# Performance work log

Measured on AMD Instinct MI355X. Metric: run time of the kernel, lower is better.

Reference implementation:

```python
"""One inference step of a hybrid decoder built from parallel head groups (Hymba-style).

Each layer computes h = RMSNorm(x). One combined input projection of h is split into three head groups that all read the same h:
  A) stick-breaking attention: 8 heads x 128, per-head QK RMS-norm, no positional encoding, strictly causal. The logit is z = q.k/sqrt(d) + b_h (learned per-head bias), beta = sigmoid(z), and A[t,s] = beta[t,s] * prod_{s<j<t}(1-beta[t,j]), evaluated in log space with a reverse cumulative sum.
  B) Mamba-2 SSD: 8 heads x 64, 2 B/C groups, state 128, causal depthwise conv (width 4) on x/B/C, chunked exact causal scan, D skip, SiLU(z) gate and gated RMSNorm.
  C) memory cross-attention: 4 heads x 128, softmax over 256 memory tokens, QK-norm.
Branches A and C are multiplied by SiLU gates of their own width; branch B uses its native z gate. The branch outputs are concatenated (1024 + 512 + 512 = 2048) and passed through one output projection, which is added to the residual stream.

Inputs:
  x_prompt (BATCH, SEQ, D_MODEL), x_sample (DEC_BATCH, DEC_SEQ, D_MODEL)
  cache_sb_k, cache_sb_v (DEPTH, N_POOL, PAGE_SIZE, 8, 128)  paged stick-breaking K/V
  state_ssm  (DEPTH, DEC_BATCH, 8, 64, 128)  SSD recurrent state
  state_conv (DEPTH, DEC_BATCH, 3, 1024)     last 3 pre-conv x/B/C rows
  cache_mem_k, cache_mem_v (DEPTH, DEC_BATCH, 256, 4, 128)  memory K/V
  page_table (DEC_BATCH, PAST_LEN // PAGE_SIZE) int32
  mem_prompt (BATCH, 256, D_MODEL), followed by the per-layer weights (leading DEPTH axis)
Outputs (tuple):
  y_prompt (BATCH, SEQ, D_MODEL), y_sample (DEC_BATCH, DEC_SEQ, D_MODEL),
  prompt_sb_k, prompt_sb_v (DEPTH, BATCH, SEQ, 8, 128),
  prompt_ssm (DEPTH, BATCH, 8, 64, 128), prompt_conv (DEPTH, BATCH, 3, 1024),
  prompt_mem_k, prompt_mem_v (DEPTH, BATCH, 256, 4, 128),
  sample_sb_k, sample_sb_v (DEPTH, DEC_BATCH, DEC_SEQ, 8, 128),
  sample_ssm (DEPTH, DEC_BATCH, 8, 64, 128), sample_conv (DEPTH, DEC_BATCH, 3, 1024)
"""
import math
import jax, jax.numpy as jnp
from jax import lax

D_MODEL = 2048
BATCH = 4
SEQ = 2048
DEPTH = 1
DEC_BATCH = 8
DEC_SEQ = 8
PAST_LEN = 16384
PAGE_SIZE = 128

SB_HEADS = 8
SB_HEAD_DIM = 128
SB_WIDTH = SB_HEADS * SB_HEAD_DIM
SB_BIAS_HI = -1.0
SB_BIAS_LO = -10.0
SSD_HEADS = 8
SSD_HEAD_DIM = 64
SSD_WIDTH = SSD_HEADS * SSD_HEAD_DIM
SSD_GROUPS = 2
SSD_STATE = 128
CONV_WIDTH = 4
SSD_CHUNK = 128
XBC_WIDTH = SSD_WIDTH + 2 * SSD_GROUPS * SSD_STATE
MEM_TOKENS = 256
MEM_HEADS = 4
MEM_HEAD_DIM = 128
MEM_WIDTH = MEM_HEADS * MEM_HEAD_DIM
MIX_WIDTH = SB_WIDTH + SSD_WIDTH + MEM_WIDTH
Q_BLOCK = 128
EPS = 1e-6
IN_WIDTHS = (SB_WIDTH, SB_WIDTH, SB_WIDTH, SB_WIDTH, SSD_WIDTH, XBC_WIDTH, SSD_HEADS, MEM_WIDTH, MEM_WIDTH)
IN_WIDTH = 4 * SB_WIDTH + SSD_WIDTH + XBC_WIDTH + SSD_HEADS + 2 * MEM_WIDTH


def rmsnorm(x, w):
    x32 = x.astype(jnp.float32)
    y = x32 * lax.rsqrt(jnp.mean(x32 * x32, axis=-1, keepdims=True) + EPS)
    return (y * w.astype(jnp.float32)).astype(x.dtype)


def split_projection(proj):
    offsets, acc = [], 0
    for w in IN_WIDTHS[:-1]:
        acc += w
        offsets.append(acc)
    return jnp.split(proj, offsets, axis=-1)


def memory_kv(mem, mem_norm_w, w_mem_kv, mem_k_norm):
    b, m, _ = mem.shape
    k, v = jnp.split(rmsnorm(mem, mem_norm_w) @ w_mem_kv, 2, axis=-1)
    k = rmsnorm(k.reshape(b, m, MEM_HEADS, MEM_HEAD_DIM), mem_k_norm)
    return k, v.reshape(b, m, MEM_HEADS, MEM_HEAD_DIM)


def stick_breaking_attend(q, k, v, sb_bias, q_pos, k_pos):
    z = jnp.einsum('bqhd,bkhd->bhqk', q, k).astype(jnp.float32) * (SB_HEAD_DIM ** -0.5)
    z = z + sb_bias.astype(jnp.float32)[None, :, None, None]
    mask = (k_pos[None, :] < q_pos[:, None])[None, None]
    log_fail = jnp.where(mask, jax.nn.log_sigmoid(-z), 0.0)
    log_between = lax.cumsum(log_fail, axis=3, reverse=True) - log_fail
    w = jnp.where(mask, jnp.exp(jax.nn.log_sigmoid(z) + log_between), 0.0)
    return jnp.einsum('bhqk,bkhd->bqhd', w.astype(v.dtype), v)


def stick_breaking_prompt(q, k, v, sb_bias):
    b, s, h, d = q.shape
    nb = s // Q_BLOCK
    q_blocks = jnp.moveaxis(q.reshape(b, nb, Q_BLOCK, h, d), 1, 0)
    pos = jnp.arange(s, dtype=jnp.int32)
    out = lax.map(lambda blk: stick_breaking_attend(blk[0], k, v, sb_bias, blk[1], pos),
                  (q_blocks, pos.reshape(nb, Q_BLOCK)))
    return jnp.moveaxis(out, 0, 1).reshape(b, s, h, d)


def causal_conv(xbc, prefix, conv_w, conv_b):
    length = xbc.shape[1]
    xp = jnp.concatenate([prefix.astype(xbc.dtype), xbc], axis=1)
    out = conv_b + sum(xp[:, j:j + length] * conv_w[j] for j in range(CONV_WIDTH))
    return jax.nn.silu(out), xp[:, -(CONV_WIDTH - 1):]


def ssd_scan(x, dt, a, b_in, c_in, h0, d_skip):
    f32 = jnp.float32
    bsz, length = x.shape[:2]
    chunk = min(SSD_CHUNK, length)
    n_chunks = -(-length // chunk)
    pad = n_chunks * chunk - length
    r = SSD_HEADS // SSD_GROUPS

    def prep(arr):
        arr = arr.astype(f32)
        if pad:
            arr = jnp.pad(arr, [(0, 0), (0, pad)] + [(0, 0)] * (arr.ndim - 2))
        return arr.reshape((bsz, n_chunks, chunk) + arr.shape[2:])

    xc = prep(x).reshape(bsz, n_chunks, chunk, SSD_GROUPS, r, SSD_HEAD_DIM)
    dtc = prep(dt).reshape(bsz, n_chunks, chunk, SSD_GROUPS, r)
    bc, cc = prep(b_in), prep(c_in)
    cs = jnp.cumsum(dtc * a.reshape(SSD_GROUPS, r), axis=2)
    xdt = xc * dtc[..., None]
    causal = jnp.tril(jnp.ones((chunk, chunk), bool))[:, :, None, None]
    seg = cs[:, :, :, None] - cs[:, :, None, :]
    decay = jnp.exp(jnp.where(causal, seg, -jnp.inf))
    cb = jnp.einsum('bclgn,bcsgn->bclsg', cc, bc)
    y_diag = jnp.einsum('bclsg,bclsgr,bcsgrp->bclgrp', cb, decay, xdt)
    to_end = jnp.exp(cs[:, :, -1:] - cs)
    states = jnp.einsum('bclgn,bclgr,bclgrp->bcgrpn', bc, to_end, xdt)
    chunk_decay = jnp.exp(cs[:, :, -1])

    def step(h, inp):
        st, dec = inp
        return h * dec[..., None, None] + st, h

    h_init = h0.astype(f32).reshape(bsz, SSD_GROUPS, r, SSD_HEAD_DIM, SSD_STATE)
    h_final, h_prev = lax.scan(step, h_init, (jnp.moveaxis(states, 1, 0), jnp.moveaxis(chunk_decay, 1, 0)))
    h_prev = jnp.moveaxis(h_prev, 0, 1)
    y_off = jnp.einsum('bclgn,bcgrpn,bclgr->bclgrp', cc, h_prev, jnp.exp(cs))
    y = y_diag + y_off + xc * d_skip.astype(f32).reshape(SSD_GROUPS, r)[:, :, None]
    y = y.reshape(bsz, n_chunks * chunk, SSD_HEADS, SSD_HEAD_DIM)[:, :length]
    return y, h_final.reshape(bsz, SSD_HEADS, SSD_HEAD_DIM, SSD_STATE)


def mixer_layer(x, past_k, past_v, conv_prefix, ssm_init, mem_k, mem_v, norm_w, w_in,
                sb_q_norm, sb_k_norm, sb_bias, conv_w, conv_b, dt_bias, a_log, d_skip, ssd_norm_w,
                mem_q_norm, w_out):
    b, t, _ = x.shape
    q, k, v, g_sb, z, xbc, dt_raw, q_mem, g_mem = split_projection(rmsnorm(x, norm_w) @ w_in)
    q = rmsnorm(q.reshape(b, t, SB_HEADS, SB_HEAD_DIM), sb_q_norm)
    k = rmsnorm(k.reshape(b, t, SB_HEADS, SB_HEAD_DIM), sb_k_norm)
    v = v.reshape(b, t, SB_HEADS, SB_HEAD_DIM)
    if past_k is None:
        sb = stick_breaking_prompt(q, k, v, sb_bias)
    else:
        past = past_k.shape[1]
        k_all = jnp.concatenate([past_k.astype(k.dtype), k], axis=1)
        v_all = jnp.concatenate([past_v.astype(v.dtype), v], axis=1)
        sb = stick_breaking_attend(q, k_all, v_all, sb_bias, past + jnp.arange(t, dtype=jnp.int32),
                                   jnp.arange(past + t, dtype=jnp.int32))
    sb = sb.reshape(b, t, SB_WIDTH) * jax.nn.silu(g_sb)
    xbc_act, conv_new = causal_conv(xbc, conv_prefix, conv_w, conv_b)
    xs, bm, cm = jnp.split(xbc_act, [SSD_WIDTH, SSD_WIDTH + SSD_GROUPS * SSD_STATE], axis=-1)
    dt = jax.nn.softplus(dt_raw.astype(jnp.float32) + dt_bias.astype(jnp.float32))
    a = -jnp.exp(a_log.astype(jnp.float32))
    y, ssm_new = ssd_scan(xs.reshape(b, t, SSD_HEADS, SSD_HEAD_DIM), dt, a,
                          bm.reshape(b, t, SSD_GROUPS, SSD_STATE), cm.reshape(b, t, SSD_GROUPS, SSD_STATE),
                          ssm_init, d_skip)
    ssd = rmsnorm(y.reshape(b, t, SSD_WIDTH) * jax.nn.silu(z.astype(jnp.float32)), ssd_norm_w).astype(x.dtype)
    qm = rmsnorm(q_mem.reshape(b, t, MEM_HEADS, MEM_HEAD_DIM), mem_q_norm)
    s = jnp.einsum('bqhd,bmhd->bhqm', qm, mem_k).astype(jnp.float32) * (MEM_HEAD_DIM ** -0.5)
    p = jax.nn.softmax(s, axis=-1)
    mo = jnp.einsum('bhqm,bmhd->bqhd', p.astype(mem_v.dtype), mem_v).reshape(b, t, MEM_WIDTH) * jax.nn.silu(g_mem)
    mix = jnp.concatenate([sb, ssd, mo.astype(x.dtype)], axis=-1)
    return x + mix @ w_out, k, v, conv_new, ssm_new


def setup_inputs(seed: int = 0) -> dict:
    key = jax.random.key(seed)
    ks = jax.random.split(key, 32)
    f32 = jnp.float32
    n_pages = PAST_LEN // PAGE_SIZE
    n_pool = (5 * DEC_BATCH * n_pages + 3) // 4

    def nrm(k, shape, scale=1.0):
        return scale * jax.random.normal(k, shape, f32)

    def gain(k, shape):
        return 1.0 + 0.02 * jax.random.normal(k, shape, f32)

    dt0 = jnp.exp(jax.random.uniform(ks[20], (DEPTH, SSD_HEADS), f32, math.log(1e-3), math.log(1e-1)))
    page_table = jax.random.permutation(ks[9], n_pool)[:DEC_BATCH * n_pages]
    sb_bias = jnp.linspace(SB_BIAS_HI, SB_BIAS_LO, SB_HEADS, dtype=f32)[None] + nrm(ks[25], (DEPTH, SB_HEADS), 0.1)
    return {
        'x_prompt': nrm(ks[0], (BATCH, SEQ, D_MODEL)),
        'x_sample': nrm(ks[1], (DEC_BATCH, DEC_SEQ, D_MODEL)),
        'cache_sb_k': nrm(ks[2], (DEPTH, n_pool, PAGE_SIZE, SB_HEADS, SB_HEAD_DIM)),
        'cache_sb_v': nrm(ks[3], (DEPTH, n_pool, PAGE_SIZE, SB_HEADS, SB_HEAD_DIM)),
        'state_ssm': nrm(ks[4], (DEPTH, DEC_BATCH, SSD_HEADS, SSD_HEAD_DIM, SSD_STATE), 0.1),
        'state_conv': nrm(ks[5], (DEPTH, DEC_BATCH, CONV_WIDTH - 1, XBC_WIDTH)),
        'cache_mem_k': nrm(ks[6], (DEPTH, DEC_BATCH, MEM_TOKENS, MEM_HEADS, MEM_HEAD_DIM)),
        'cache_mem_v': nrm(ks[7], (DEPTH, DEC_BATCH, MEM_TOKENS, MEM_HEADS, MEM_HEAD_DIM)),
        'page_table': page_table.reshape(DEC_BATCH, n_pages).astype(jnp.int32),
        'mem_prompt': nrm(ks[8], (BATCH, MEM_TOKENS, D_MODEL)),
        'norm_w': gain(ks[10], (DEPTH, D_MODEL)),
        'w_in': nrm(ks[11], (DEPTH, D_MODEL, IN_WIDTH), D_MODEL ** -0.5),
        'sb_q_norm': gain(ks[12], (DEPTH, SB_HEAD_DIM)),
        'sb_k_norm': gain(ks[13], (DEPTH, SB_HEAD_DIM)),
        'sb_bias': sb_bias,
        'conv_w': nrm(ks[14], (DEPTH, CONV_WIDTH, XBC_WIDTH), CONV_WIDTH ** -0.5),
        'conv_b': nrm(ks[15], (DEPTH, XBC_WIDTH), 0.01),
        'dt_bias': dt0 + jnp.log(-jnp.expm1(-dt0)),
        'a_log': jnp.log(jax.random.uniform(ks[16], (DEPTH, SSD_HEADS), f32, 1.0, 16.0)),
        'd_skip': 1.0 + 0.1 * jax.random.normal(ks[17], (DEPTH, SSD_HEADS), f32),
        'ssd_norm_w': gain(ks[18], (DEPTH, SSD_WIDTH)),
        'mem_norm_w': gain(ks[19], (DEPTH, D_MODEL)),
        'w_mem_kv': nrm(ks[21], (DEPTH, D_MODEL, 2 * MEM_WIDTH), D_MODEL ** -0.5),
        'mem_q_norm': gain(ks[22], (DEPTH, MEM_HEAD_DIM)),
        'mem_k_norm': gain(ks[23], (DEPTH, MEM_HEAD_DIM)),
        'w_out': nrm(ks[24], (DEPTH, MIX_WIDTH, D_MODEL), MIX_WIDTH ** -0.5),
    }


def reference(x_prompt, x_sample, cache_sb_k, cache_sb_v, state_ssm, state_conv, cache_mem_k,
              cache_mem_v, page_table, mem_prompt, norm_w, w_in, sb_q_norm, sb_k_norm, sb_bias,
              conv_w, conv_b, dt_bias, a_log, d_skip, ssd_norm_w, mem_norm_w, w_mem_kv, mem_q_norm,
              mem_k_norm, w_out):
    n_seq = page_table.shape[0]
    yp, ys = x_prompt, x_sample
    pk, pv, pssm, pconv, pmk, pmv = [], [], [], [], [], []
    sk, sv, sssm, sconv = [], [], [], []
    for layer in range(DEPTH):
        mk, mv = memory_kv(mem_prompt, mem_norm_w[layer], w_mem_kv[layer], mem_k_norm[layer])
        zero_conv = jnp.zeros((yp.shape[0], CONV_WIDTH - 1, XBC_WIDTH), yp.dtype)
        zero_ssm = jnp.zeros((yp.shape[0], SSD_HEADS, SSD_HEAD_DIM, SSD_STATE), jnp.float32)
        yp, k_new, v_new, conv_new, ssm_new = mixer_layer(
            yp, None, None, zero_conv, zero_ssm, mk, mv, norm_w[layer], w_in[layer],
            sb_q_norm[layer], sb_k_norm[layer], sb_bias[layer], conv_w[layer], conv_b[layer],
            dt_bias[layer], a_log[layer], d_skip[layer], ssd_norm_w[layer], mem_q_norm[layer],
            w_out[layer])
        pk.append(k_new); pv.append(v_new); pssm.append(ssm_new); pconv.append(conv_new)
        pmk.append(mk); pmv.append(mv)
        past_k = cache_sb_k[layer][page_table].reshape(n_seq, -1, SB_HEADS, SB_HEAD_DIM)
        past_v = cache_sb_v[layer][page_table].reshape(n_seq, -1, SB_HEADS, SB_HEAD_DIM)
        ys, k_new, v_new, conv_new, ssm_new = mixer_layer(
            ys, past_k, past_v, state_conv[layer], state_ssm[layer], cache_mem_k[layer],
            cache_mem_v[layer], norm_w[layer], w_in[layer], sb_q_norm[layer], sb_k_norm[layer],
            sb_bias[layer], conv_w[layer], conv_b[layer], dt_bias[layer], a_log[layer],
            d_skip[layer], ssd_norm_w[layer], mem_q_norm[layer], w_out[layer])
        sk.append(k_new); sv.append(v_new); sssm.append(ssm_new); sconv.append(conv_new)
    return (yp, ys, jnp.stack(pk), jnp.stack(pv), jnp.stack(pssm), jnp.stack(pconv),
            jnp.stack(pmk), jnp.stack(pmv), jnp.stack(sk), jnp.stack(sv), jnp.stack(sssm),
            jnp.stack(sconv))
```

## Files before the change

### kernel.hip

```cpp
#include <hip/hip_runtime.h>
#include <cstdio>
#include <cstdint>

#ifndef MK_N_LAUNCHES
#define MK_N_LAUNCHES 1
#endif

constexpr int DM = 2048, NBATCH = 4, SEQ = 2048, MP = NBATCH * SEQ;
constexpr int DSEQ = 8, DTOK = 8, MS = DSEQ * DTOK;
constexpr int MVALID = MP + MS, MROWS = 8448;
constexpr int NIN = 6664, NPAD = 6912;
constexpr int MEMT = 256, MMEM = NBATCH * MEMT;
constexpr int NPAGES = 128, PAGE = 128, PAST = NPAGES * PAGE;
constexpr float EPS = 1e-6f;
constexpr float LOG2E = 1.4426950408889634f;
constexpr float QSCALE = 0.08838834764831845f * LOG2E;

constexpr size_t O_YP = 0, O_YS = 16777216, O_PK = 16908288, O_PV = 25296896, O_PSSM = 33685504, O_PCONV = 33947648,
                 O_PMK = 33959936, O_PMV = 34484224, O_SK = 35008512, O_SV = 35074048, O_SSSM = 35139584, O_SCONV = 35663872;

constexpr size_t MiB = 1u << 20;
constexpr size_t WS_CTL = 0, CTL_BYTES = 1 * MiB;
constexpr size_t WS_WIN = 2 * MiB;
constexpr size_t WS_WM = 32 * MiB;
constexpr size_t WS_WOUT = 38 * MiB;
constexpr size_t WS_H = 48 * MiB;
constexpr size_t WS_HM = 84 * MiB;
constexpr size_t WS_PROJ = 90 * MiB;
constexpr int PC_Q = 0, PC_K = 1024, PC_V = 2048, PC_GSB = 3072, PC_Z = 4096, PC_XBC = 4608, PC_MQ = 5632, PC_GM = 6144;
constexpr size_t WS_DT = 210 * MiB;
constexpr size_t WS_MKN = 211 * MiB;
constexpr size_t WS_MVB = 213 * MiB;
constexpr size_t WS_CMK = 215 * MiB;
constexpr size_t WS_CMV = 218 * MiB;
constexpr size_t WS_SSQ = 221 * MiB;
constexpr size_t WS_FPART = 222 * MiB;
constexpr size_t WS_MIX = 224 * MiB;
constexpr size_t WS_YZ = 260 * MiB;
constexpr size_t WS_OPART = 280 * MiB;
constexpr size_t WS_END = 316 * MiB;

constexpr int CW_BAR = 4096;
constexpr int CW_QUEUE = 64;

constexpr int LDS_BYTES = 163840;
constexpr int RING_BYTES = 131072;
constexpr int LDS_CTLW = LDS_BYTES - 256;

#define LAS __attribute__((address_space(3)))
typedef unsigned short bf16_t;
typedef short bf16x8 __attribute__((ext_vector_type(8)));
typedef short s16x4 __attribute__((ext_vector_type(4)));
typedef float f32x2 __attribute__((ext_vector_type(2)));
typedef float f32x4 __attribute__((ext_vector_type(4)));
typedef float f32x16 __attribute__((ext_vector_type(16)));
typedef unsigned u32x2 __attribute__((ext_vector_type(2)));
typedef unsigned u32x4 __attribute__((ext_vector_type(4)));

__device__ __forceinline__ unsigned cvtpk(float lo, float hi) { unsigned r; asm volatile("v_cvt_pk_bf16_f32 %0, %1, %2" : "=v"(r) : "v"(lo), "v"(hi)); return r; }
__device__ __forceinline__ float bf_lo(unsigned w) { return __uint_as_float(w << 16); }
__device__ __forceinline__ float bf_hi(unsigned w) { return __uint_as_float(w & 0xffff0000u); }
__device__ __forceinline__ float bf2f(bf16_t b) { return __uint_as_float(((unsigned)b) << 16); }
__device__ __forceinline__ bf16_t f2bf(float f) { return (bf16_t)(cvtpk(f, 0.f) & 0xffffu); }
__device__ __forceinline__ float wave_sum(float v) {
#pragma unroll
    for (int o = 1; o < 64; o <<= 1) v += __shfl_xor(v, o);
    return v;
}
__device__ __forceinline__ float fast_exp2(float x) { return __builtin_amdgcn_exp2f(x); }
__device__ __forceinline__ float fast_rcp(float x) { return __builtin_amdgcn_rcpf(x); }
__device__ __forceinline__ float silu_f(float x) { return x * fast_rcp(1.f + fast_exp2(-x * LOG2E)); }

#define XB_TMO      128
#define XB_XCNT(j)  (256  + 64 * (j))
#define XB_XSUB(j)  (1280 + 64 * (j))
#define XB_XGEN(j)  (2304 + 64 * (j))
#define XB_TOP      3328
#define XB_TOPGEN   3392
#define XCD_BAR_WORDS 3456
#define XB_SPIN_CAP (1u << 18)

__device__ __forceinline__ unsigned xb_ld(unsigned* p)              { return __hip_atomic_load(p, __ATOMIC_RELAXED, __HIP_MEMORY_SCOPE_AGENT); }
__device__ __forceinline__ unsigned xb_add(unsigned* p, unsigned v) { return __hip_atomic_fetch_add(p, v, __ATOMIC_RELAXED, __HIP_MEMORY_SCOPE_AGENT); }
__device__ __forceinline__ unsigned xb_xcc_id() { return (unsigned)__builtin_amdgcn_s_getreg((3 << 11) | 20) & 0xFu; }
#define XB_SPIN(cond, bar) do { unsigned _sp = 0; while (cond) { __builtin_amdgcn_s_sleep(1); \
    if ((++_sp & 255u) == 0u) { if (xb_ld(&(bar)[XB_TMO])) break; if (_sp > XB_SPIN_CAP) { atomicAdd(&(bar)[XB_TMO], 1u); break; } } } } while (0)

struct XcdBarrier { unsigned* bar; unsigned x; volatile LAS unsigned* st; };

__device__ __forceinline__ XcdBarrier xcd_barrier_post(unsigned* bar, volatile LAS unsigned* st) {
    XcdBarrier b; b.bar = bar; b.x = xb_xcc_id(); b.st = st;
    if (threadIdx.x == 0) (void)xb_add(&bar[XB_XCNT(b.x)], 1u);
    return b;
}
__device__ __forceinline__ void xcd_barrier_complete(unsigned* bar, unsigned x, unsigned& nloc, unsigned& nx) {
    const unsigned G = gridDim.x * gridDim.y * gridDim.z;
    unsigned sum, cnt, mine, sp = 0u;
    for (;;) {
        sum = 0u; cnt = 0u; mine = 0u;
#pragma unroll
        for (unsigned j = 0; j < 16; ++j) { const unsigned c = xb_ld(&bar[XB_XCNT(j)]); sum += c; cnt += (c > 0u) ? 1u : 0u; mine = (j == x) ? c : mine; }
        if (sum == G) break;
        __builtin_amdgcn_s_sleep(1);
        if ((++sp & 255u) == 0u) { if (xb_ld(&bar[XB_TMO])) break; if (sp > XB_SPIN_CAP) { atomicAdd(&bar[XB_TMO], 1u); break; } }
    }
    nloc = mine > 0u ? mine : 1u; nx = cnt > 0u ? cnt : 1u;
}
__device__ __forceinline__ void xcd_barrier(const XcdBarrier& b) {
    asm volatile("s_waitcnt vmcnt(0)" ::: "memory");
    __syncthreads();
    if (threadIdx.x == 0) {
        unsigned* bar = b.bar;
        __builtin_amdgcn_s_waitcnt(0);
        unsigned nloc = b.st[0], nx = b.st[1];
        if (nloc == 0u) { xcd_barrier_complete(bar, b.x, nloc, nx); b.st[0] = nloc; b.st[1] = nx; }
        const unsigned old = xb_add(&bar[XB_XSUB(b.x)], 1u);
        const unsigned gen = old / nloc;
        if (old + 1u == (gen + 1u) * nloc) {
            __builtin_amdgcn_fence(__ATOMIC_RELEASE, "agent");
            asm volatile("s_waitcnt vmcnt(0)" ::: "memory");
            const unsigned og = xb_add(&bar[XB_TOP], 1u);
            const unsigned tg = og / nx;
            if (og + 1u == (tg + 1u) * nx) xb_add(&bar[XB_TOPGEN], 1u);
            else XB_SPIN(xb_ld(&bar[XB_TOPGEN]) == tg, bar);
            __builtin_amdgcn_fence(__ATOMIC_ACQUIRE, "agent");
            xb_add(&bar[XB_XGEN(b.x)], 1u);
            asm volatile("s_waitcnt vmcnt(0)" ::: "memory");
        } else {
            XB_SPIN(xb_ld(&bar[XB_XGEN(b.x)]) == gen, bar);
            __builtin_amdgcn_fence(__ATOMIC_ACQUIRE, "agent");
            asm volatile("s_waitcnt vmcnt(0)" ::: "memory");
        }
    }
    __syncthreads();
}

namespace pg8 {
constexpr int BM = 256, BK = 64, HALF = 128, HTB = HALF * BK * 2, STAGE_BYTES = 8 * HTB, NXCD = 8, WGM = 8;
__host__ __device__ __forceinline__ int lds_byte(int r, int c) { const int st = (r >> 4) * 2 + (c >> 5), rr = r & 15, cc = c & 31, ob = rr * 64 + cc * 2; return st * 1024 + (ob ^ (((ob >> 9) & 1) << 5)); }
__host__ __device__ __forceinline__ void stage_rc(int b, int& R, int& C) { const int st = b / 1024, sb = b % 1024, swz = sb ^ (((sb >> 9) & 1) << 5); R = (st >> 1) * 16 + swz / 64; C = (st & 1) * 32 + (swz % 64) / 2; }

struct Unit { int pm, pn, sel; };
struct Gemm { const bf16_t* A0; const bf16_t* B0; const bf16_t* A1; const bf16_t* B1; int K; };

struct Order {
    int nM, nN, nwg, n1M, n1N, G, c;
    __device__ void init(int nM_, int nN_, int n1M_, int n1N_, int G_, int c_) { nM = nM_; nN = nN_; nwg = nM * nN; n1M = n1M_; n1N = n1N_; G = G_; c = c_; }
    __device__ bool next(int i, Unit& u) const {
        const long L = (long)i * G + c;
        if (L >= nwg + n1M * n1N) return false;
        if (L >= nwg) { const int r = (int)L - nwg; u.pm = r / n1N; u.pn = r % n1N; u.sel = 1; return true; }
        int wgid = (int)L; { const int q = nwg / NXCD, r = nwg % NXCD, xcd = wgid % NXCD, off = wgid / NXCD; wgid = (xcd < r ? xcd * (q + 1) : r * (q + 1) + (xcd - r) * q) + off; }
        const int nig = WGM * nN, gid = wgid / nig, fm = gid * WGM, gsz = (nM - fm) < WGM ? (nM - fm) : WGM;
        u.pm = fm + ((wgid % nig) % gsz); u.pn = (wgid % nig) / gsz; u.sel = 0; return true;
    }
};

template <class Epi>
__device__ __forceinline__ void gemm_phase(LAS unsigned char* lds, const Gemm g, const Order& S, const Epi& E) {
    const int tid = threadIdx.x, wid = __builtin_amdgcn_readfirstlane(tid >> 6), lane = tid & 63, wr = wid >> 2, wc = wid & 3, fr = lane & 15, fq = lane >> 4;
    const int K = g.K, nt = K / BK;
    unsigned voffA[2];
#pragma unroll
    for (int i = 0; i < 2; ++i) { int R, C; stage_rc(tid * 16 + i * 8192, R, C); voffA[i] = (unsigned)(R * K + C) * 2u; }
    const size_t kstep = (size_t)(BK * 2);
    const size_t hstep = (size_t)HALF * K * 2;
    const size_t tstep = 2 * hstep;
    const unsigned ldsw = (unsigned)wid * 1024u;
    const int aoff = lds_byte(wr * 64 + fr, fq * 8), boff = lds_byte(wc * 32 + fr, fq * 8);
#define PG8_SA(b, h) (((b) * 2 + (h)) * HTB)
#define PG8_SB(b, h) ((4 + (b) * 2 + (h)) * HTB)
#define PG8_STAGE(bufoff, gbase) do { _Pragma("unroll") for (int _i = 0; _i < 2; ++_i) \
        __builtin_amdgcn_global_load_lds((const unsigned*)((const char*)(gbase) + voffA[_i]), (LAS unsigned*)(lds + (bufoff) + ldsw + _i * 8192), 16, 0, 0); } while (0)
#define PG8_LDA(dst, b, h) do { _Pragma("unroll") for (int m = 0; m < 4; ++m) _Pragma("unroll") for (int k = 0; k < 2; ++k) dst[m][k] = *(const LAS bf16x8*)(lds + PG8_SA(b, h) + aoff + m * 2048 + k * 1024); } while (0)
#define PG8_LDB(dst, b, h) do { _Pragma("unroll") for (int n = 0; n < 2; ++n) _Pragma("unroll") for (int k = 0; k < 2; ++k) dst[n][k] = *(const LAS bf16x8*)(lds + PG8_SB(b, h) + boff + n * 2048 + k * 1024); } while (0)
#define PG8_MMA(ai, bj, At, Bt) do { __builtin_amdgcn_s_setprio(1); _Pragma("unroll") for (int m = 0; m < 4; ++m) _Pragma("unroll") for (int n = 0; n < 2; ++n) _Pragma("unroll") for (int k = 0; k < 2; ++k) \
        acc[ai][bj][m][n] = __builtin_amdgcn_mfma_f32_16x16x32_bf16(Bt[n][k], At[m][k], acc[ai][bj][m][n], 0, 0, 0); __builtin_amdgcn_s_setprio(0); } while (0)
#define PG8_WAIT_V(n) asm volatile("s_waitcnt vmcnt(" #n ")" ::: "memory")
#define PG8_WAIT_L(n) asm volatile("s_waitcnt lgkmcnt(" #n ")" ::: "memory")
#define PG8_BAR __builtin_amdgcn_s_barrier()
#define PG8_SCHED __builtin_amdgcn_sched_barrier(0)
    Unit cur, nxt; int ui = 0;
    if (!S.next(0, cur)) return;
    f32x4 acc[2][2][4][2];
#pragma unroll
    for (int a = 0; a < 2; ++a)
#pragma unroll
        for (int b = 0; b < 2; ++b)
#pragma unroll
            for (int m = 0; m < 4; ++m)
#pragma unroll
                for (int n = 0; n < 2; ++n) acc[a][b][m][n] = (f32x4){0.f, 0.f, 0.f, 0.f};
    bf16x8 At[4][2], B0[2][2], B1[2][2];
    const char* cA = (const char*)(cur.sel ? g.A1 : g.A0) + (size_t)cur.pm * tstep; const char* cB = (const char*)(cur.sel ? g.B1 : g.B0) + (size_t)cur.pn * tstep;
    PG8_STAGE(PG8_SB(0, 0), cB); PG8_STAGE(PG8_SB(0, 1), cB + hstep); PG8_STAGE(PG8_SA(0, 0), cA); PG8_STAGE(PG8_SA(0, 1), cA + hstep);
    if (wr == 1) PG8_BAR;
    PG8_WAIT_V(2); PG8_BAR;
    PG8_STAGE(PG8_SB(1, 0), cB + kstep); PG8_STAGE(PG8_SA(1, 0), cA + kstep); PG8_STAGE(PG8_SB(1, 1), cB + hstep + kstep);
    PG8_WAIT_V(6); PG8_BAR;
    for (;;) {
        const bool has_next = S.next(ui + 1, nxt);
        const char* nA = has_next ? (const char*)(nxt.sel ? g.A1 : g.A0) + (size_t)nxt.pm * tstep : cA; const char* nB = has_next ? (const char*)(nxt.sel ? g.B1 : g.B0) + (size_t)nxt.pn * tstep : cB;
        for (int t = 0; t < nt; t += 2) {
            const bool last = (t == nt - 2);
            const char* a1 = cA + (size_t)(t + 1) * kstep;
            const char* a2 = last ? nA : cA + (size_t)(t + 2) * kstep; const char* b2 = last ? nB : cB + (size_t)(t + 2) * kstep;
            const char* a3 = a2 + kstep; const char* b3 = b2 + kstep;
            PG8_LDB(B0, 0, 0); PG8_LDB(B1, 0, 1); PG8_SCHED; PG8_LDA(At, 0, 0); PG8_STAGE(PG8_SA(1, 1), a1 + hstep);
            PG8_WAIT_V(8); PG8_WAIT_L(0); PG8_BAR; PG8_MMA(0, 0, At, B0); PG8_MMA(0, 1, At, B1); PG8_BAR; PG8_SCHED;
            PG8_LDA(At, 0, 1); PG8_STAGE(PG8_SB(0, 0), b2); PG8_STAGE(PG8_SB(0, 1), b2 + hstep); PG8_STAGE(PG8_SA(0, 0), a2);
            PG8_WAIT_V(8); PG8_WAIT_L(0); PG8_BAR; PG8_MMA(1, 0, At, B0); PG8_MMA(1, 1, At, B1); PG8_BAR; PG8_SCHED;
            PG8_LDB(B0, 1, 0); PG8_LDB(B1, 1, 1); PG8_SCHED; PG8_LDA(At, 1, 0); PG8_STAGE(PG8_SA(0, 1), a2 + hstep);
            PG8_WAIT_V(8); PG8_WAIT_L(0); PG8_BAR; PG8_MMA(0, 0, At, B0); PG8_MMA(0, 1, At, B1); PG8_BAR; PG8_SCHED;
            PG8_LDA(At, 1, 1); PG8_STAGE(PG8_SB(1, 0), b3); PG8_STAGE(PG8_SB(1, 1), b3 + hstep); PG8_STAGE(PG8_SA(1, 0), a3);
            PG8_WAIT_V(8); PG8_WAIT_L(0); PG8_BAR; PG8_MMA(1, 0, At, B0); PG8_MMA(1, 1, At, B1); PG8_BAR; PG8_SCHED;
        }
        if (wr == 0) PG8_BAR;
        E(acc, cur, wr, wc, fr, fq);
        if (!has_next) break;
#pragma unroll
        for (int a = 0; a < 2; ++a)
#pragma unroll
            for (int b = 0; b < 2; ++b)
#pragma unroll
                for (int m = 0; m < 4; ++m)
#pragma unroll
                    for (int n = 0; n < 2; ++n) acc[a][b][m][n] = (f32x4){0.f, 0.f, 0.f, 0.f};
        cur = nxt; cA = nA; cB = nB; ++ui;
        if (wr == 1) PG8_BAR;
    }
    PG8_WAIT_V(0);
    PG8_BAR;
#undef PG8_SA
#undef PG8_SB
#undef PG8_STAGE
#undef PG8_LDA
#undef PG8_LDB
#undef PG8_MMA
#undef PG8_WAIT_V
#undef PG8_WAIT_L
#undef PG8_BAR
#undef PG8_SCHED
}
typedef f32x4 Acc[2][2][4][2];
__device__ __forceinline__ void store_f32(const Acc& acc, float* base, int ld, int rl0, int cl0, int valid) {
#pragma unroll
    for (int ai = 0; ai < 2; ++ai)
#pragma unroll
        for (int m = 0; m < 4; ++m) { const int row = rl0 + ai * HALF + m * 16; if (row < valid) { float* rp = base + (size_t)row * ld + cl0;
#pragma unroll
            for (int bj = 0; bj < 2; ++bj)
#pragma unroll
                for (int n = 0; n < 2; ++n) *(f32x4*)(rp + bj * HALF + n * 16) = acc[ai][bj][m][n]; } }
}
__device__ __forceinline__ void store_bf16(const Acc& acc, bf16_t* base, int ld, int rl0, int cl0) {
#pragma unroll
    for (int ai = 0; ai < 2; ++ai)
#pragma unroll
        for (int m = 0; m < 4; ++m) { const int row = rl0 + ai * HALF + m * 16; bf16_t* rp = base + (size_t)row * ld + cl0;
#pragma unroll
            for (int bj = 0; bj < 2; ++bj)
#pragma unroll
                for (int n = 0; n < 2; ++n) { const f32x4 a = acc[ai][bj][m][n]; u32x2 w; w.x = cvtpk(a[0], a[1]); w.y = cvtpk(a[2], a[3]); *(u32x2*)(rp + bj * HALF + n * 16) = w; } }
}
}

struct Params {
    const float* in[26];
    float* out;
    unsigned char* ws;
    int ph_lo, ph_hi;
};
enum { I_XP = 0, I_XS, I_CK, I_CV, I_SSM, I_SCONV, I_CMK, I_CMV, I_PT, I_MEM, I_NORMW, I_WIN, I_QNORM, I_KNORM, I_SBBIAS, I_CONVW, I_CONVB, I_DTBIAS, I_ALOG, I_DSKIP,
       I_SSDNW, I_MEMNW, I_WMEM, I_MQNORM, I_MKNORM, I_WOUT };

template <int MAP>
__device__ __forceinline__ void p0_transpose_item(const float* W, int K, int Nsrc, int N, bf16_t* WT, LAS float* scr, int item, int lane) {
    const int nblk = N / 32, kb = item / nblk, nb = item % nblk, k0 = 64 * kb, n0 = 32 * nb;
    const int nd = n0 + (lane & 31);
    int ns = nd; bool ok = true;
    if (MAP == 1) { if (nd < 5632) ns = nd; else if (nd < 6656) ns = nd + 8; else if (nd < 6664) ns = nd - 1024; else { ns = 0; ok = false; } }
#pragma unroll 8
    for (int i = 0; i < 32; ++i) { const int kk = 2 * i + (lane >> 5); scr[kk * 33 + (lane & 31)] = ok ? W[(size_t)(k0 + kk) * Nsrc + ns] : 0.f; }
    asm volatile("s_waitcnt lgkmcnt(0)" ::: "memory");
    const int c = lane & 7;
#pragma unroll
    for (int j = 0; j < 4; ++j) { const int n = (lane >> 3) + 8 * j; const LAS float* s = scr + (8 * c) * 33 + n;
        u32x4 o; o.x = cvtpk(s[0 * 33], s[1 * 33]); o.y = cvtpk(s[2 * 33], s[3 * 33]); o.z = cvtpk(s[4 * 33], s[5 * 33]); o.w = cvtpk(s[6 * 33], s[7 * 33]);
        *(u32x4*)(WT + (size_t)(n0 + n) * K + k0 + 8 * c) = o; }
    asm volatile("s_waitcnt lgkmcnt(0)" ::: "memory");
}
__device__ __forceinline__ void rms_row_to_bf16(const float* xrow, const float* gain, bf16_t* orow, int lane) {
    const f32x4* xr = (const f32x4*)xrow + lane; const f32x4* gr = (const f32x4*)gain + lane;
    f32x4 v[8]; float s = 0.f;
#pragma unroll
    for (int j = 0; j < 8; ++j) { v[j] = xr[64 * j]; s += (v[j].x * v[j].x + v[j].y * v[j].y) + (v[j].z * v[j].z + v[j].w * v[j].w); }
    const float rs = 1.f / sqrtf(wave_sum(s) * (1.f / DM) + EPS);
    u32x2* o8 = (u32x2*)orow + lane;
#pragma unroll
    for (int j = 0; j < 8; ++j) { const f32x4 g = gr[64 * j]; u32x2 w; w.x = cvtpk(v[j].x * rs * g.x, v[j].y * rs * g.y); w.y = cvtpk(v[j].z * rs * g.z, v[j].w * rs * g.w); o8[64 * j] = w; }
}
__device__ __forceinline__ void phase0(const Params& p, LAS unsigned char* lds, int vcu, int G) {
    const int tid = threadIdx.x, lane = tid & 63, wave = __builtin_amdgcn_readfirstlane(tid >> 6);
    LAS float* scr = (LAS float*)(lds + wave * 16384);
    const int gw = vcu * 8 + wave, NGW = G * 8;
    bf16_t* WinT = (bf16_t*)(p.ws + WS_WIN); bf16_t* WmT = (bf16_t*)(p.ws + WS_WM); bf16_t* WoutT = (bf16_t*)(p.ws + WS_WOUT);
    constexpr int I_IN = (DM / 64) * (NPAD / 32), I_M = (DM / 64) * (1024 / 32), I_O = (DM / 64) * (DM / 32);
    for (int it = gw; it < I_IN + I_M + I_O; it += NGW) {
        int r = it;
        if (r < I_IN) { p0_transpose_item<1>(p.in[I_WIN], DM, NIN, NPAD, WinT, scr, r, lane); continue; } r -= I_IN;
        if (r < I_M) { p0_transpose_item<0>(p.in[I_WMEM], DM, 1024, 1024, WmT, scr, r, lane); continue; } r -= I_M;
        p0_transpose_item<0>(p.in[I_WOUT], DM, DM, DM, WoutT, scr, r, lane);
    }
    bf16_t* H = (bf16_t*)(p.ws + WS_H); bf16_t* HM = (bf16_t*)(p.ws + WS_HM);
    for (int m = gw; m < MVALID + MMEM; m += NGW) {
        if (m < MP) rms_row_to_bf16(p.in[I_XP] + (size_t)m * DM, p.in[I_NORMW], H + (size_t)m * DM, lane);
        else if (m < MVALID) rms_row_to_bf16(p.in[I_XS] + (size_t)(m - MP) * DM, p.in[I_NORMW], H + (size_t)m * DM, lane);
        else rms_row_to_bf16(p.in[I_MEM] + (size_t)(m - MVALID) * DM, p.in[I_MEMNW], HM + (size_t)(m - MVALID) * DM, lane);
    }
    const int gt = vcu * 512 + tid, NGT = G * 512;
    u32x4* cmk = (u32x4*)(p.ws + WS_CMK); u32x4* cmv = (u32x4*)(p.ws + WS_CMV);
    constexpr int N8 = DSEQ * MEMT * 512 / 8;
    for (int i = gt; i < 2 * N8; i += NGT) { const bool isk = i < N8; const int j = isk ? i : i - N8; const f32x4* s = (const f32x4*)(isk ? p.in[I_CMK] : p.in[I_CMV]) + 2 * (size_t)j;
        const f32x4 a = s[0], b = s[1]; u32x4 o; o.x = cvtpk(a.x, a.y); o.y = cvtpk(a.z, a.w); o.z = cvtpk(b.x, b.y); o.w = cvtpk(b.z, b.w); (isk ? cmk : cmv)[j] = o; }
}

struct Epi1 {
    bf16_t* PROJ; float* DT; float* out;
    __device__ __forceinline__ void operator()(const pg8::Acc& acc, const pg8::Unit& u, int wr, int wc, int fr, int fq) const {
        int rl0 = wr * 64 + fr, cl0 = wc * 32 + 4 * fq;
        asm volatile("" : "+v"(rl0), "+v"(cl0));
        const int pn = u.pn; const size_t r0 = (size_t)u.pm * 256;
        float* fbase = nullptr; int fld = 1024, valid = 256;
        if (u.sel == 1) { fbase = out + (pn < 2 ? O_PMK : O_PMV) + r0 * 512 + (pn & 1) * 256; fld = 512; }
        else if (pn >= 4 && pn < 12) {
            if (u.pm < 32) fbase = out + (pn < 8 ? O_PK : O_PV) + r0 * 1024 + (pn & 3) * 256;
            else { fbase = out + (pn < 8 ? O_SK : O_SV) + (pn & 3) * 256; valid = MS; } }
        if (fbase) pg8::store_f32(acc, fbase, fld, rl0, cl0, valid);
        if (u.sel == 0) {
            pg8::store_bf16(acc, PROJ + r0 * NPAD + pn * 256, NPAD, rl0, cl0);
            if (pn == 26 && wc == 0 && fq < 2) {
#pragma unroll
                for (int ai = 0; ai < 2; ++ai)
#pragma unroll
                    for (int m = 0; m < 4; ++m) { const int row = rl0 + ai * 128 + m * 16; *(f32x4*)(DT + (r0 + row) * 8 + 4 * fq) = acc[ai][0][m][0]; } }
        }
    }
};

__device__ __forceinline__ float group16_sum(float v) { v += __shfl_xor(v, 1); v += __shfl_xor(v, 2); v += __shfl_xor(v, 4); v += __shfl_xor(v, 8); return v; }
__device__ __forceinline__ void phase2(const Params& p, int vcu, int G) {
    const int tid = threadIdx.x, lane = tid & 63, wave = __builtin_amdgcn_readfirstlane(tid >> 6);
    const int gw = vcu * 8 + wave, NGW = G * 8;
    const int sub = lane & 15, grp = lane >> 4;
    bf16_t* PROJ = (bf16_t*)(p.ws + WS_PROJ);
    bf16_t* MKn = (bf16_t*)(p.ws + WS_MKN); bf16_t* MVb = (bf16_t*)(p.ws + WS_MVB);
    f32x4 gq[2], gk[2], gmq[2], gmk[2];
#pragma unroll
    for (int j = 0; j < 2; ++j) { gq[j] = *(const f32x4*)(p.in[I_QNORM] + sub * 8 + 4 * j) * QSCALE; gk[j] = *(const f32x4*)(p.in[I_KNORM] + sub * 8 + 4 * j);
                                  gmq[j] = *(const f32x4*)(p.in[I_MQNORM] + sub * 8 + 4 * j) * QSCALE; gmk[j] = *(const f32x4*)(p.in[I_MKNORM] + sub * 8 + 4 * j); }
    for (int row = gw; row < MVALID + MMEM; row += NGW) {
        if (row < MVALID) {
#pragma unroll
            for (int ps = 0; ps < 2; ++ps) { u32x4* qp = (u32x4*)(PROJ + (size_t)row * NPAD + PC_Q + (ps * 4 + grp) * 128 + sub * 8); const u32x4 w = *qp;
                float v[8] = {bf_lo(w.x), bf_hi(w.x), bf_lo(w.y), bf_hi(w.y), bf_lo(w.z), bf_hi(w.z), bf_lo(w.w), bf_hi(w.w)}; float s = 0.f;
#pragma unroll
                for (int k = 0; k < 8; ++k) s += v[k] * v[k];
                const float rs = 1.f / sqrtf(group16_sum(s) * (1.f / 128.f) + EPS);
                u32x4 o; o.x = cvtpk(v[0] * rs * gq[0].x, v[1] * rs * gq[0].y); o.y = cvtpk(v[2] * rs * gq[0].z, v[3] * rs * gq[0].w); o.z = cvtpk(v[4] * rs * gq[1].x, v[5] * rs * gq[1].y); o.w = cvtpk(v[6] * rs * gq[1].z, v[7] * rs * gq[1].w);
                *qp = o; }
            { u32x4* qp = (u32x4*)(PROJ + (size_t)row * NPAD + PC_MQ + grp * 128 + sub * 8); const u32x4 w = *qp;
                float v[8] = {bf_lo(w.x), bf_hi(w.x), bf_lo(w.y), bf_hi(w.y), bf_lo(w.z), bf_hi(w.z), bf_lo(w.w), bf_hi(w.w)}; float s = 0.f;
#pragma unroll
                for (int k = 0; k < 8; ++k) s += v[k] * v[k];
                const float rs = 1.f / sqrtf(group16_sum(s) * (1.f / 128.f) + EPS);
                u32x4 o; o.x = cvtpk(v[0] * rs * gmq[0].x, v[1] * rs * gmq[0].y); o.y = cvtpk(v[2] * rs * gmq[0].z, v[3] * rs * gmq[0].w); o.z = cvtpk(v[4] * rs * gmq[1].x, v[5] * rs * gmq[1].y); o.w = cvtpk(v[6] * rs * gmq[1].z, v[7] * rs * gmq[1].w);
                *qp = o; }
            float* krow = (row < MP) ? p.out + O_PK + (size_t)row * 1024 : p.out + O_SK + (size_t)(row - MP) * 1024;
#pragma unroll
            for (int ps = 0; ps < 2; ++ps) { f32x4* kp = (f32x4*)(krow + (ps * 4 + grp) * 128 + sub * 8); f32x4 a = kp[0], b = kp[1];
                float s = (a.x * a.x + a.y * a.y) + (a.z * a.z + a.w * a.w) + (b.x * b.x + b.y * b.y) + (b.z * b.z + b.w * b.w);
                const float rs = 1.f / sqrtf(group16_sum(s) * (1.f / 128.f) + EPS);
                a = a * rs * gk[0]; b = b * rs * gk[1]; kp[0] = a; kp[1] = b;
                u32x4 o; o.x = cvtpk(a.x, a.y); o.y = cvtpk(a.z, a.w); o.z = cvtpk(b.x, b.y); o.w = cvtpk(b.z, b.w);
                *(u32x4*)(PROJ + (size_t)row * NPAD + PC_K + (ps * 4 + grp) * 128 + sub * 8) = o; }
        } else {
            const int mr = row - MVALID;
            { f32x4* kp = (f32x4*)(p.out + O_PMK + (size_t)mr * 512 + grp * 128 + sub * 8); f32x4 a = kp[0], b = kp[1];
                float s = (a.x * a.x + a.y * a.y) + (a.z * a.z + a.w * a.w) + (b.x * b.x + b.y * b.y) + (b.z * b.z + b.w * b.w);
                const float rs = 1.f / sqrtf(group16_sum(s) * (1.f / 128.f) + EPS);
                a = a * rs * gmk[0]; b = b * rs * gmk[1]; kp[0] = a; kp[1] = b;
                u32x4 o; o.x = cvtpk(a.x, a.y); o.y = cvtpk(a.z, a.w); o.z = cvtpk(b.x, b.y); o.w = cvtpk(b.z, b.w);
                *(u32x4*)(MKn + (size_t)mr * 512 + grp * 128 + sub * 8) = o; }
            { const f32x4* vp = (const f32x4*)(p.out + O_PMV + (size_t)mr * 512 + grp * 128 + sub * 8); const f32x4 a = vp[0], b = vp[1];
                u32x4 o; o.x = cvtpk(a.x, a.y); o.y = cvtpk(a.z, a.w); o.z = cvtpk(b.x, b.y); o.w = cvtpk(b.z, b.w);
                *(u32x4*)(MVb + (size_t)mr * 512 + grp * 128 + sub * 8) = o; }
        }
    }
    const bf16_t* XBC = (const bf16_t*)(p.ws + WS_PROJ) + PC_XBC;
    const int gt = vcu * 512 + tid, NGT = G * 512;
    for (int i = gt; i < (NBATCH + DSEQ) * 3 * 1024; i += NGT) {
        const int c = i & 1023, j = (i >> 10) % 3, s = i / 3072;
        if (s < NBATCH) p.out[O_PCONV + (size_t)i] = bf2f(XBC[(size_t)(s * SEQ + SEQ - 3 + j) * NPAD + c]);
        else p.out[O_SCONV + (size_t)(i - NBATCH * 3072)] = bf2f(XBC[(size_t)(MP + (s - NBATCH) * DTOK + DTOK - 3 + j) * NPAD + c]);
    }
}

#define KSWZ(row, colB) ((row) * 256 + ((colB) ^ (((row) & 7) << 4)))
#define SBAR() __builtin_amdgcn_sched_barrier(0)
__device__ __forceinline__ int crow(int r, int hi) { return (r & 3) + 8 * (r >> 2) + 4 * hi; }
__device__ __forceinline__ int v_st(int k, int c) { const int kk = (k & ~0xC) | ((k & 4) << 1) | ((k & 8) >> 1); return ((kk >> 3) * 4 + (c >> 5)) * 512 + ((kk & 7) * 32 + (c & 31)) * 2; }
__device__ __forceinline__ int v_rd_base(int lane) { return ((lane & 3) << 3) | (((lane >> 2) & 3) << 6) | (((lane >> 4) & 1) << 5) | (((lane >> 5) & 1) << 8); }
constexpr int v_rd_off(int d0, int ks, int half) { return d0 * 512 + ks * 4096 + half * 2048; }
template <int OFF> __device__ __forceinline__ s16x4 tr_read(int vb) {
    s16x4 r; asm volatile("ds_read_b64_tr_b16 %0, %1 offset:%2" : "=&v"(r) : "v"(vb), "i"(OFF) : "memory"); return r;
}
#define PKV(L, H) (bf16x8){L[0], L[1], L[2], L[3], H[0], H[1], H[2], H[3]}
template <int D0, int KS0> __device__ __forceinline__ void pv_one(f32x16& od, int vb, const bf16x8* pa) {
    const s16x4 l0 = tr_read<v_rd_off(D0, KS0, 0)>(vb), h0 = tr_read<v_rd_off(D0, KS0, 1)>(vb), l1 = tr_read<v_rd_off(D0, KS0 + 1, 0)>(vb), h1 = tr_read<v_rd_off(D0, KS0 + 1, 1)>(vb);
    asm volatile("s_waitcnt lgkmcnt(0)" ::: "memory"); SBAR();
    od = __builtin_amdgcn_mfma_f32_32x32x16_bf16(pa[0], PKV(l0, h0), od, 0, 0, 0);
    od = __builtin_amdgcn_mfma_f32_32x32x16_bf16(pa[1], PKV(l1, h1), od, 0, 0, 0);
}
template <int KS0> __device__ __forceinline__ void pv_blk(f32x16* o, int vb, const bf16x8* pa) {
    pv_one<0, KS0>(o[0], vb, pa); pv_one<1, KS0>(o[1], vb, pa); pv_one<2, KS0>(o[2], vb, pa); pv_one<3, KS0>(o[3], vb, pa);
}
__device__ __forceinline__ void pack_p(const f32x16& P, bf16x8& out0, bf16x8& out1) {
#define PK4(BASE, OUT) do { unsigned a0 = cvtpk(P[BASE + 0], P[BASE + 1]), a1 = cvtpk(P[BASE + 2], P[BASE + 3]);   \
    unsigned b0 = cvtpk(P[BASE + 4], P[BASE + 5]), b1 = cvtpk(P[BASE + 6], P[BASE + 7]);                              \
    auto r0 = __builtin_amdgcn_permlane32_swap(a0, b0, false, false); auto r1 = __builtin_amdgcn_permlane32_swap(a1, b1, false, false); \
    u32x4 w = {r0[0], r1[0], r0[1], r1[1]}; OUT = *reinterpret_cast<bf16x8*>(&w); } while (0)
    PK4(0, out0); PK4(8, out1);
#undef PK4
}
template <int NB, bool MASK> __device__ __forceinline__ void sb_transform(f32x16* P, float& R, int hi, int kpos0, int qpos) {
    float T[NB][4];
#pragma unroll
    for (int b = 0; b < NB; ++b)
#pragma unroll
        for (int g = 0; g < 4; ++g) {
            float be[4], f[4];
#pragma unroll
            for (int i = 0; i < 4; ++i) {
                const float z = fmaxf(P[b][4 * g + i], -100.f);
                const float e = fast_exp2(-z), rc = fast_rcp(1.f + e);
                be[i] = rc; f[i] = e * rc;
                if (MASK) { const bool ok = (kpos0 + 32 * b + 8 * g + 4 * hi + i) < qpos; be[i] = ok ? be[i] : 0.f; f[i] = ok ? f[i] : 1.f; }
            }
            const float e2 = f[3], e1 = f[2] * f[3], e0 = f[1] * e1;
            T[b][g] = f[0] * e0;
            P[b][4 * g + 0] = be[0] * e0; P[b][4 * g + 1] = be[1] * e1; P[b][4 * g + 2] = be[2] * e2; P[b][4 * g + 3] = be[3];
        }
    float E = R;
#pragma unroll
    for (int b = NB - 1; b >= 0; --b)
#pragma unroll
        for (int g = 3; g >= 0; --g) {
            const float To = __shfl_xor(T[b][g], 32);
            const float Eg = hi ? E : E * To;
#pragma unroll
            for (int i = 0; i < 4; ++i) P[b][4 * g + i] *= Eg;
            E = E * T[b][g] * To;
        }
    R = E;
}

struct AttnArgs {
    const bf16_t* Q; int qstride;
    const bf16_t* K; const bf16_t* V; int kvstride;
    int ntiles;
    int qpos0;
    int nvalid;
    float bias2;
    const bf16_t* gate; int gstride;
    bf16_t* out; int ostride;
};
template <int MODE>
__device__ __forceinline__ void attn_unit(LAS unsigned char* lds, const bf16_t* aQ, int aqstride, const bf16_t* aK, const bf16_t* aV, int akvstride, int antiles, int aqpos0, int anvalid, float abias2,
                                      const bf16_t* agate, int agstride, bf16_t* aout, int aostride) {
    AttnArgs a; a.Q = aQ; a.qstride = aqstride; a.K = aK; a.V = aV; a.kvstride = akvstride; a.ntiles = antiles; a.qpos0 = aqpos0; a.nvalid = anvalid; a.bias2 = abias2;
    a.gate = agate; a.gstride = agstride; a.out = aout; a.ostride = aostride;
    int tid = threadIdx.x; asm volatile("" : "+v"(tid));
    const int wid = __builtin_amdgcn_readfirstlane(tid >> 6), lane = tid & 63, r32 = lane & 31, hi = lane >> 5;
    constexpr int SHM_V = 16384, SHM_K = 16384;
    LAS unsigned char* V_lds = lds; LAS unsigned char* K_lds = lds + 2 * SHM_V;
    LAS float* wsf = (LAS float*)(lds + 2 * SHM_V + 2 * SHM_K) + wid * 64;
    f32x16 o[4];
#pragma unroll
    for (int d = 0; d < 4; ++d) o[d] = f32x16{};
    bf16x8 qr[8];
    { int qrow = wid * 32 + r32; qrow = qrow < a.nvalid ? qrow : a.nvalid - 1;
      const bf16_t* Qw = a.Q + (size_t)qrow * a.qstride + hi * 8;
#pragma unroll
      for (int d0 = 0; d0 < 8; ++d0) qr[d0] = *(const bf16x8*)(Qw + d0 * 16); }
    const int sr = tid >> 4, sc = (tid & 15) * 8, vst0 = v_st(sr, sc), vst1 = v_st(32 + sr, sc);
    const int vb0 = (int)(uintptr_t)V_lds + v_rd_base(lane);
    bf16x8 sv0, sv1, sk0, sk1;
#define SLOAD(k0) do { sv0 = *(const bf16x8*)(a.V + (size_t)((k0) + sr) * a.kvstride + sc); sv1 = *(const bf16x8*)(a.V + (size_t)((k0) + 32 + sr) * a.kvstride + sc); \
    sk0 = *(const bf16x8*)(a.K + (size_t)((k0) + sr) * a.kvstride + sc); sk1 = *(const bf16x8*)(a.K + (size_t)((k0) + 32 + sr) * a.kvstride + sc); } while (0)
#define SWRITE(b) do { *(LAS bf16x8*)(V_lds + (b) * SHM_V + vst0) = sv0; *(LAS bf16x8*)(V_lds + (b) * SHM_V + vst1) = sv1; \
    *(LAS bf16x8*)(K_lds + (b) * SHM_K + KSWZ(sr, sc * 2)) = sk0; *(LAS bf16x8*)(K_lds + (b) * SHM_K + KSWZ(32 + sr, sc * 2)) = sk1; } while (0)
    const int nt = a.ntiles;
    float R = 1.f, lsum = 0.f;
    const int qpos = a.qpos0 + wid * 32 + r32;
    const int qmax_w = a.qpos0 + wid * 32 + 31;
    __syncthreads();
    { const int t0 = (MODE == 0) ? nt - 1 : 0; SLOAD(t0 * 64); SWRITE(0); }
    __syncthreads();
    for (int j = 0; j < nt; ++j) {
        const int cur = j & 1, t = (MODE == 0) ? nt - 1 - j : j;
        if (j + 1 < nt) { const int tn = (MODE == 0) ? t - 1 : t + 1; SLOAD(tn * 64); }
        const bool active = (MODE == 1) || (t * 64 < qmax_w);
        if (active) {
            const LAS unsigned char* Ks = K_lds + cur * SHM_K;
            const bool diag = (MODE == 0) && (t * 64 + 63 >= a.qpos0);
#define ATT_BLOCK(B) do { f32x16 pb_[1]; { const float init = (MODE == 0) ? a.bias2 : 0.f; _Pragma("unroll") for (int r = 0; r < 16; ++r) pb_[0][r] = init; } \
            _Pragma("unroll") for (int d0 = 0; d0 < 8; ++d0) { const int cb = (d0 * 16 + hi * 8) * 2; \
                const bf16x8 kf = *(const LAS bf16x8*)(Ks + KSWZ(32 * (B) + r32, cb)); \
                pb_[0] = __builtin_amdgcn_mfma_f32_32x32x16_bf16(kf, qr[d0], pb_[0], 0, 0, 0); } \
            if (MODE == 0) { if (diag) sb_transform<1, true>(pb_, R, hi, t * 64 + 32 * (B), qpos); else sb_transform<1, false>(pb_, R, hi, 0, 0); } \
            else { float ps = 0.f; _Pragma("unroll") for (int r = 0; r < 16; ++r) { pb_[0][r] = fast_exp2(pb_[0][r]); ps += pb_[0][r]; } lsum += ps; } \
            bf16x8 pa_[2]; pack_p(pb_[0], pa_[0], pa_[1]); SBAR(); \
            pv_blk<2 * (B)>(o, vb0 + cur * SHM_V, pa_); } while (0)
            ATT_BLOCK(1);
            ATT_BLOCK(0);
#undef ATT_BLOCK
        }
        if (j + 1 < nt) SWRITE(cur ^ 1);
        __syncthreads();
    }
#undef SLOAD
#undef SWRITE
    float rl[16];
    if (MODE == 1) {
        lsum += __shfl_xor(lsum, 32);
        if (hi == 0) wsf[r32] = lsum;
        asm volatile("s_waitcnt lgkmcnt(0)" ::: "memory");
#pragma unroll
        for (int r = 0; r < 16; ++r) rl[r] = fast_rcp(wsf[crow(r, hi)]);
    }
#pragma unroll
    for (int r = 0; r < 16; ++r) {
        const int row = wid * 32 + crow(r, hi);
        if (row < a.nvalid) {
#pragma unroll
            for (int d0 = 0; d0 < 4; ++d0) {
                const float gt = bf2f(a.gate[(size_t)row * a.gstride + d0 * 32 + r32]);
                float v = o[d0][r]; if (MODE == 1) v *= rl[r];
                a.out[(size_t)row * a.ostride + d0 * 32 + r32] = f2bf(v * silu_f(gt));
            }
        }
    }
}

__device__ __forceinline__ void decode_unit(const int* ptab, const float* ck, const float* cv, const float* sbbias, unsigned char* ws, LAS unsigned char* lds, int seq, int page) {
    int tid = threadIdx.x; asm volatile("" : "+v"(tid));
    const int wid = __builtin_amdgcn_readfirstlane(tid >> 6), lane = tid & 63, r32 = lane & 31, hi = lane >> 5;
    const int head = wid;
    LAS unsigned char* K_lds = lds + wid * 16384; LAS unsigned char* V_lds = K_lds + 8192;
    const int phys = __builtin_amdgcn_readfirstlane(ptab[seq * NPAGES + page]);
    const float* Kp = ck + (size_t)phys * (PAGE * 1024) + head * 128;
    const float* Vp = cv + (size_t)phys * (PAGE * 1024) + head * 128;
    const float bias2 = sbbias[head] * LOG2E;
    const bf16_t* PROJ = (const bf16_t*)(ws + WS_PROJ);
    LAS unsigned char* Q_lds = lds + RING_BYTES + wid * 2048;
    f32x16 o[4];
#pragma unroll
    for (int d = 0; d < 4; ++d) o[d] = f32x16{};
    float R = 1.f;
    const int srow = lane >> 4, scol = (lane & 15) * 8;
    const int vb0 = (int)(uintptr_t)V_lds + v_rd_base(lane);
    __syncthreads();
#pragma unroll
    for (int i = 0; i < 2; ++i) { const int c = lane + 64 * i, qrw = c >> 4, qc = (c & 15) * 8;
        *(LAS bf16x8*)(Q_lds + KSWZ(qrw, qc * 2)) = *(const bf16x8*)(PROJ + (size_t)(MP + seq * DTOK + qrw) * NPAD + PC_Q + head * 128 + qc); }
    f32x4 st[16];
#define DLOAD(src, kb) do { _Pragma("unroll") for (int i = 0; i < 8; ++i) { const f32x4* g_ = (const f32x4*)((src) + (size_t)((kb) * 32 + srow + 4 * i) * 1024 + scol); \
        st[2 * i] = __builtin_nontemporal_load(g_); st[2 * i + 1] = __builtin_nontemporal_load(g_ + 1); } } while (0)
    DLOAD(Kp, 3);
    for (int kb = 3; kb >= 0; --kb) {
#pragma unroll
        for (int i = 0; i < 8; ++i) { u32x4 w; w.x = cvtpk(st[2 * i].x, st[2 * i].y); w.y = cvtpk(st[2 * i].z, st[2 * i].w); w.z = cvtpk(st[2 * i + 1].x, st[2 * i + 1].y); w.w = cvtpk(st[2 * i + 1].z, st[2 * i + 1].w);
            *(LAS u32x4*)(K_lds + KSWZ(srow + 4 * i, scol * 2)) = w; }
        DLOAD(Vp, kb);
        f32x16 pp[1];
#pragma unroll
        for (int r = 0; r < 16; ++r) pp[0][r] = bias2;
#pragma unroll
        for (int d0 = 0; d0 < 8; ++d0) { const int cb = (d0 * 16 + hi * 8) * 2;
            const bf16x8 b0 = *(const LAS bf16x8*)(K_lds + KSWZ(r32, cb));
            const bf16x8 qf = *(const LAS bf16x8*)(Q_lds + KSWZ(r32 & 7, cb));
            pp[0] = __builtin_amdgcn_mfma_f32_32x32x16_bf16(b0, qf, pp[0], 0, 0, 0); }
        sb_transform<1, false>(pp, R, hi, 0, 0);
        bf16x8 pa[2];
        pack_p(pp[0], pa[0], pa[1]);
#pragma unroll
        for (int i = 0; i < 8; ++i) { u32x4 w; w.x = cvtpk(st[2 * i].x, st[2 * i].y); w.y = cvtpk(st[2 * i].z, st[2 * i].w); w.z = cvtpk(st[2 * i + 1].x, st[2 * i + 1].y); w.w = cvtpk(st[2 * i + 1].z, st[2 * i + 1].w);
            *(LAS u32x4*)(V_lds + v_st(srow + 4 * i, scol)) = w; }
        if (kb > 0) DLOAD(Kp, kb - 1);
        SBAR();
        pv_blk<0>(o, vb0, pa);
    }
#undef DLOAD
    float* Op = (float*)(ws + WS_OPART) + ((size_t)((seq * 8 + head) * NPAGES + page)) * (DTOK * 128);
#pragma unroll
    for (int r = 0; r < 4; ++r)
#pragma unroll
        for (int d0 = 0; d0 < 4; ++d0) Op[(r + 4 * hi) * 128 + d0 * 32 + r32] = o[d0][r];
    if (lane < 8) ((float*)(ws + WS_FPART))[((size_t)((seq * 8 + head) * NPAGES + page)) * DTOK + lane] = R;
}

constexpr int SS_LD = 272;
constexpr int SS_CM = 0, SS_BM = 34816, SS_BWT = 69632, SS_XT = 104448, SS_HB = 121856, SS_XS = 139264, SS_XS_LD = 144, SS_F = 157696;
static_assert(SS_F + 1024 <= LDS_CTLW, "SSD LDS map");
template <bool SAMPLE>
__device__ __forceinline__ void ssd_unit(unsigned char* ws, float* outp, const float* alog, const float* dtbias, const float* dskip, const float* ssm0, const float* sconv0, const float* convw, const float* convb,
                                     LAS unsigned char* lds, int bs, int h) {
    int tid = threadIdx.x; asm volatile("" : "+v"(tid));
    const int wid = __builtin_amdgcn_readfirstlane(tid >> 6), lane = tid & 63, j16 = lane & 15, ig = lane >> 4;
    const int g = h >> 2;
    const int rowbase = SAMPLE ? MP + bs * DTOK : bs * SEQ;
    constexpr int NTOK = SAMPLE ? DTOK : SEQ, NCH = SAMPLE ? 1 : SEQ / 128;
    const float a_h = -__expf(alog[h]), dtb = dtbias[h], D_h = dskip[h];
    const bf16_t* PROJ = (const bf16_t*)(ws + WS_PROJ);
    const float* DTb = (const float*)(ws + WS_DT);
    LAS float* csf = (LAS float*)(lds + SS_F); LAS float* dtf = csf + 128;
    f32x4 hs[4];
    __syncthreads();
#pragma unroll
    for (int pb = 0; pb < 4; ++pb) {
#pragma unroll
        for (int r = 0; r < 4; ++r) { const int pp = 16 * pb + 4 * ig + r, n = 16 * wid + j16;
            const float v = SAMPLE ? ssm0[((size_t)(bs * 8 + h) * 64 + pp) * 128 + n] : 0.f; hs[pb][r] = v;
            *(LAS bf16_t*)(lds + SS_HB + pp * SS_LD + n * 2) = f2bf(v); } }
    for (int c = 0; c < NCH; ++c) {
        const int crow0 = rowbase + c * 128;
        if (wid == 0) {
            float da[2], dtv[2];
#pragma unroll
            for (int q = 0; q < 2; ++q) { const int l = lane + 64 * q; float dt = 0.f;
                if (c * 128 + l < NTOK) { const float x = DTb[(size_t)(crow0 + l) * 8 + h] + dtb; dt = (x > 20.f) ? x : log1pf(__expf(x)); }
                dtv[q] = dt; da[q] = dt * a_h; }
#pragma unroll
            for (int q = 0; q < 2; ++q) {
#pragma unroll
                for (int o = 1; o < 64; o <<= 1) { const float t = __shfl_up(da[q], o); if (lane >= o) da[q] += t; } }
            const float tot0 = __shfl(da[0], 63);
            csf[lane] = da[0]; csf[lane + 64] = da[1] + tot0; dtf[lane] = dtv[0]; dtf[lane + 64] = dtv[1];
        }
        __syncthreads();
        const float cs_end = csf[127];
        for (int it = tid; it < 1280; it += 512) {
            const int cc = it % 40, rg = it / 40, l0 = 4 * rg;
            const int ch0 = (cc < 8) ? h * 64 + 8 * cc : (cc < 24) ? 512 + g * 128 + 8 * (cc - 8) : 768 + g * 128 + 8 * (cc - 24);
            float raw[7][8];
#pragma unroll
            for (int r = 0; r < 7; ++r) { const int l = l0 - 3 + r; const int tpos = c * 128 + l;
                if (tpos >= 0 && tpos < NTOK) { const u32x4 w = *(const u32x4*)(PROJ + (size_t)(crow0 + l) * NPAD + PC_XBC + ch0);
                    raw[r][0] = bf_lo(w.x); raw[r][1] = bf_hi(w.x); raw[r][2] = bf_lo(w.y); raw[r][3] = bf_hi(w.y); raw[r][4] = bf_lo(w.z); raw[r][5] = bf_hi(w.z); raw[r][6] = bf_lo(w.w); raw[r][7] = bf_hi(w.w); }
                else if (SAMPLE && tpos < 0) { const f32x4* s = (const f32x4*)(sconv0 + ((size_t)bs * 3 + (3 + tpos)) * 1024 + ch0); const f32x4 u0 = s[0], u1 = s[1];
                    raw[r][0] = u0.x; raw[r][1] = u0.y; raw[r][2] = u0.z; raw[r][3] = u0.w; raw[r][4] = u1.x; raw[r][5] = u1.y; raw[r][6] = u1.z; raw[r][7] = u1.w; }
                else {
#pragma unroll
                    for (int k = 0; k < 8; ++k) raw[r][k] = 0.f; } }
            float cw[4][8], cbv[8];
#pragma unroll
            for (int jj = 0; jj < 4; ++jj) { const f32x4* s = (const f32x4*)(convw + jj * 1024 + ch0); const f32x4 u0 = s[0], u1 = s[1];
                cw[jj][0] = u0.x; cw[jj][1] = u0.y; cw[jj][2] = u0.z; cw[jj][3] = u0.w; cw[jj][4] = u1.x; cw[jj][5] = u1.y; cw[jj][6] = u1.z; cw[jj][7] = u1.w; }
            { const f32x4* s = (const f32x4*)(convb + ch0); const f32x4 u0 = s[0], u1 = s[1];
                cbv[0] = u0.x; cbv[1] = u0.y; cbv[2] = u0.z; cbv[3] = u0.w; cbv[4] = u1.x; cbv[5] = u1.y; cbv[6] = u1.z; cbv[7] = u1.w; }
            float ov[4][8];
#pragma unroll
            for (int r = 0; r < 4; ++r) { const bool live = (c * 128 + l0 + r) < NTOK;
#pragma unroll
                for (int k = 0; k < 8; ++k) { float v = cbv[k];
#pragma unroll
                    for (int jj = 0; jj < 4; ++jj) v = fmaf(raw[r + jj][k], cw[jj][k], v);
                    ov[r][k] = live ? silu_f(v) : 0.f; } }
            if (cc < 8) {
                float dtl[4];
#pragma unroll
                for (int r = 0; r < 4; ++r) dtl[r] = dtf[l0 + r];
#pragma unroll
                for (int r = 0; r < 4; ++r) { u32x4 w; w.x = cvtpk(ov[r][0], ov[r][1]); w.y = cvtpk(ov[r][2], ov[r][3]); w.z = cvtpk(ov[r][4], ov[r][5]); w.w = cvtpk(ov[r][6], ov[r][7]);
                    *(LAS u32x4*)(lds + SS_XS + (l0 + r) * SS_XS_LD + cc * 16) = w; }
#pragma unroll
                for (int k = 0; k < 8; ++k) { u32x2 w; w.x = cvtpk(ov[0][k] * dtl[0], ov[1][k] * dtl[1]); w.y = cvtpk(ov[2][k] * dtl[2], ov[3][k] * dtl[3]);
                    *(LAS u32x2*)(lds + SS_XT + (8 * cc + k) * SS_LD + l0 * 2) = w; }
            } else if (cc < 24) {
                const int n0 = 8 * (cc - 8);
                float wl[4];
#pragma unroll
                for (int r = 0; r < 4; ++r) wl[r] = __expf(cs_end - csf[l0 + r]);
#pragma unroll
                for (int r = 0; r < 4; ++r) { u32x4 w; w.x = cvtpk(ov[r][0], ov[r][1]); w.y = cvtpk(ov[r][2], ov[r][3]); w.z = cvtpk(ov[r][4], ov[r][5]); w.w = cvtpk(ov[r][6], ov[r][7]);
                    *(LAS u32x4*)(lds + SS_BM + (l0 + r) * SS_LD + n0 * 2) = w; }
#pragma unroll
                for (int k = 0; k < 8; ++k) { u32x2 w; w.x = cvtpk(ov[0][k] * wl[0], ov[1][k] * wl[1]); w.y = cvtpk(ov[2][k] * wl[2], ov[3][k] * wl[3]);
                    *(LAS u32x2*)(lds + SS_BWT + (n0 + k) * SS_LD + l0 * 2) = w; }
            } else {
                const int n0 = 8 * (cc - 24);
#pragma unroll
                for (int r = 0; r < 4; ++r) { u32x4 w; w.x = cvtpk(ov[r][0], ov[r][1]); w.y = cvtpk(ov[r][2], ov[r][3]); w.z = cvtpk(ov[r][4], ov[r][5]); w.w = cvtpk(ov[r][6], ov[r][7]);
                    *(LAS u32x4*)(lds + SS_CM + (l0 + r) * SS_LD + n0 * 2) = w; }
            }
        }
        __syncthreads();
        f32x4 cb[8];
#pragma unroll
        for (int sb = 0; sb < 8; ++sb) cb[sb] = f32x4{0.f, 0.f, 0.f, 0.f};
#pragma unroll
        for (int ks = 0; ks < 4; ++ks) {
            const bf16x8 af = *(const LAS bf16x8*)(lds + SS_CM + (16 * wid + j16) * SS_LD + (32 * ks + 8 * ig) * 2);
#pragma unroll
            for (int sb = 0; sb < 8; ++sb) { const bf16x8 bf = *(const LAS bf16x8*)(lds + SS_BM + (16 * sb + j16) * SS_LD + (32 * ks + 8 * ig) * 2);
                cb[sb] = __builtin_amdgcn_mfma_f32_16x16x32_bf16(af, bf, cb[sb], 0, 0, 0); } }
        { const float dec = __expf(cs_end);
#pragma unroll
          for (int pb = 0; pb < 4; ++pb) hs[pb] = hs[pb] * dec;
#pragma unroll
          for (int ks = 0; ks < 4; ++ks) {
              const bf16x8 bf = *(const LAS bf16x8*)(lds + SS_BWT + (16 * wid + j16) * SS_LD + (32 * ks + 8 * ig) * 2);
#pragma unroll
              for (int pb = 0; pb < 4; ++pb) { const bf16x8 af = *(const LAS bf16x8*)(lds + SS_XT + (16 * pb + j16) * SS_LD + (32 * ks + 8 * ig) * 2);
                  hs[pb] = __builtin_amdgcn_mfma_f32_16x16x32_bf16(af, bf, hs[pb], 0, 0, 0); } } }
        __syncthreads();
        {
            float csl[4];
#pragma unroll
            for (int r = 0; r < 4; ++r) csl[r] = csf[16 * wid + 4 * ig + r];
#pragma unroll
            for (int sb = 0; sb < 8; ++sb) { const int s = 16 * sb + j16; const float css = csf[s];
#pragma unroll
                for (int r = 0; r < 4; ++r) { const int l = 16 * wid + 4 * ig + r; const float gv = (s <= l) ? cb[sb][r] * __expf(csl[r] - css) : 0.f;
                    *(LAS bf16_t*)(lds + SS_BM + l * SS_LD + s * 2) = f2bf(gv); } }
        }
        f32x4 yd[4], yo[4];
#pragma unroll
        for (int pb = 0; pb < 4; ++pb) { yd[pb] = f32x4{0.f, 0.f, 0.f, 0.f}; yo[pb] = f32x4{0.f, 0.f, 0.f, 0.f}; }
#pragma unroll
        for (int ks = 0; ks < 4; ++ks) {
            const bf16x8 ag = *(const LAS bf16x8*)(lds + SS_BM + (16 * wid + j16) * SS_LD + (32 * ks + 8 * ig) * 2);
            const bf16x8 ac = *(const LAS bf16x8*)(lds + SS_CM + (16 * wid + j16) * SS_LD + (32 * ks + 8 * ig) * 2);
#pragma unroll
            for (int pb = 0; pb < 4; ++pb) {
                const bf16x8 bx = *(const LAS bf16x8*)(lds + SS_XT + (16 * pb + j16) * SS_LD + (32 * ks + 8 * ig) * 2);
                const bf16x8 bh = *(const LAS bf16x8*)(lds + SS_HB + (16 * pb + j16) * SS_LD + (32 * ks + 8 * ig) * 2);
                yd[pb] = __builtin_amdgcn_mfma_f32_16x16x32_bf16(ag, bx, yd[pb], 0, 0, 0);
                yo[pb] = __builtin_amdgcn_mfma_f32_16x16x32_bf16(ac, bh, yo[pb], 0, 0, 0); } }
        {
            float* YZ = (float*)(ws + WS_YZ); float* SSQ = (float*)(ws + WS_SSQ);
#pragma unroll
            for (int r = 0; r < 4; ++r) { const int l = 16 * wid + 4 * ig + r; const float el = __expf(csf[l]); float sq = 0.f;
                const bool live = (c * 128 + l) < NTOK; const size_t grow = (size_t)(crow0 + l);
#pragma unroll
                for (int pb = 0; pb < 4; ++pb) { const int pp = 16 * pb + j16;
                    const float xv = bf2f(*(const LAS bf16_t*)(lds + SS_XS + l * SS_XS_LD + pp * 2));
                    float y = yd[pb][r] + el * yo[pb][r] + D_h * xv;
                    if (live) { const float zv = bf2f(PROJ[grow * NPAD + PC_Z + h * 64 + pp]); y *= silu_f(zv); YZ[grow * 512 + h * 64 + pp] = y; sq += y * y; } }
                sq = group16_sum(sq);
                if (live && j16 == 0) SSQ[grow * 8 + h] = sq; }
        }
        __syncthreads();
#pragma unroll
        for (int pb = 0; pb < 4; ++pb)
#pragma unroll
            for (int r = 0; r < 4; ++r) *(LAS bf16_t*)(lds + SS_HB + (16 * pb + 4 * ig + r) * SS_LD + (16 * wid + j16) * 2) = f2bf(hs[pb][r]);
    }
    float* So = outp + (SAMPLE ? O_SSSM : O_PSSM) + (size_t)(bs * 8 + h) * 64 * 128;
#pragma unroll
    for (int pb = 0; pb < 4; ++pb)
#pragma unroll
        for (int r = 0; r < 4; ++r) So[(16 * pb + 4 * ig + r) * 128 + 16 * wid + j16] = hs[pb][r];
}

constexpr int U_SSDP = 32, U_SB = 256, U_DEC = DSEQ * NPAGES, U_MEMP = NBATCH * 8 * 4, U_SSDS = 64, U_MEMS = DSEQ * 4;
#define QUEUE_LOOP(qi, total, ...) for (;;) { __syncthreads(); if (threadIdx.x == 0) ctlw[16] = __hip_atomic_fetch_add(qbase + 64 * (qi), 1u, __ATOMIC_RELAXED, __HIP_MEMORY_SCOPE_AGENT); \
        __syncthreads(); const int u = (int)ctlw[16]; if (u >= (total)) break; __VA_ARGS__ }
__device__ __forceinline__ void phase3(const Params& p, LAS unsigned char* lds, volatile LAS unsigned* ctlw) {
    unsigned* qbase = (unsigned*)(p.ws + WS_CTL) + CW_QUEUE;
    const bf16_t* PROJ = (const bf16_t*)(p.ws + WS_PROJ);
    bf16_t* MIX = (bf16_t*)(p.ws + WS_MIX);
    QUEUE_LOOP(0, U_SSDP, { ssd_unit<false>(p.ws, p.out, p.in[I_ALOG], p.in[I_DTBIAS], p.in[I_DSKIP], p.in[I_SSM], p.in[I_SCONV], p.in[I_CONVW], p.in[I_CONVB], lds, u >> 3, u & 7); })
    if (blockIdx.x & 1) {
        QUEUE_LOOP(1, U_DEC, { decode_unit((const int*)p.in[I_PT], p.in[I_CK], p.in[I_CV], p.in[I_SBBIAS], p.ws, lds, u >> 7, u & 127); })
    }
    QUEUE_LOOP(2, U_SB, {
        const int i = 7 - (u >> 5), bh = u & 31, b = bh >> 3, h = bh & 7;
        attn_unit<0>(lds, PROJ + (size_t)(b * SEQ + i * 256) * NPAD + PC_Q + h * 128, NPAD,
                     PROJ + (size_t)(b * SEQ) * NPAD + PC_K + h * 128, PROJ + (size_t)(b * SEQ) * NPAD + PC_V + h * 128, NPAD,
                     4 * (i + 1), i * 256, 256, p.in[I_SBBIAS][h] * LOG2E,
                     PROJ + (size_t)(b * SEQ + i * 256) * NPAD + PC_GSB + h * 128, NPAD, MIX + (size_t)(b * SEQ + i * 256) * 2048 + h * 128, 2048); })
    QUEUE_LOOP(1, U_DEC, { decode_unit((const int*)p.in[I_PT], p.in[I_CK], p.in[I_CV], p.in[I_SBBIAS], p.ws, lds, u >> 7, u & 127); })
    QUEUE_LOOP(3, U_MEMP + U_MEMS, {
        if (u < U_MEMP) { const int hm = u & 3, qb = (u >> 2) & 7, b = u >> 5; const size_t r0 = (size_t)(b * SEQ + qb * 256);
            attn_unit<1>(lds, PROJ + r0 * NPAD + PC_MQ + hm * 128, NPAD, (const bf16_t*)(p.ws + WS_MKN) + (size_t)(b * MEMT) * 512 + hm * 128, (const bf16_t*)(p.ws + WS_MVB) + (size_t)(b * MEMT) * 512 + hm * 128, 512,
                         4, 0, 256, 0.f, PROJ + r0 * NPAD + PC_GM + hm * 128, NPAD, MIX + r0 * 2048 + 1536 + hm * 128, 2048); }
        else { const int v = u - U_MEMP, hm = v & 3, sq = v >> 2; const size_t r0 = (size_t)(MP + sq * DTOK);
            attn_unit<1>(lds, PROJ + r0 * NPAD + PC_MQ + hm * 128, NPAD, (const bf16_t*)(p.ws + WS_CMK) + (size_t)(sq * MEMT) * 512 + hm * 128, (const bf16_t*)(p.ws + WS_CMV) + (size_t)(sq * MEMT) * 512 + hm * 128, 512,
                         4, 0, DTOK, 0.f, PROJ + r0 * NPAD + PC_GM + hm * 128, NPAD, MIX + r0 * 2048 + 1536 + hm * 128, 2048); } })
    QUEUE_LOOP(4, U_SSDS, { ssd_unit<true>(p.ws, p.out, p.in[I_ALOG], p.in[I_DTBIAS], p.in[I_DSKIP], p.in[I_SSM], p.in[I_SCONV], p.in[I_CONVW], p.in[I_CONVB], lds, u >> 3, u & 7); })
}

__device__ __forceinline__ void phase4(const Params& p, int vcu, int G) {
    const int tid = threadIdx.x, lane = tid & 63, wave = __builtin_amdgcn_readfirstlane(tid >> 6);
    const int gw = vcu * 8 + wave, NGW = G * 8;
    bf16_t* MIX = (bf16_t*)(p.ws + WS_MIX); const float* YZ = (const float*)(p.ws + WS_YZ); const float* SSQ = (const float*)(p.ws + WS_SSQ);
    const bf16_t* PROJ = (const bf16_t*)(p.ws + WS_PROJ);
    f32x4 gw4[2]; gw4[0] = *(const f32x4*)(p.in[I_SSDNW] + lane * 8); gw4[1] = *(const f32x4*)(p.in[I_SSDNW] + lane * 8 + 4);
    for (int row = gw; row < MVALID; row += NGW) {
        const f32x4 s0 = *(const f32x4*)(SSQ + (size_t)row * 8), s1 = *(const f32x4*)(SSQ + (size_t)row * 8 + 4);
        const float ssq = ((s0.x + s0.y) + (s0.z + s0.w)) + ((s1.x + s1.y) + (s1.z + s1.w));
        const float rs = 1.f / sqrtf(ssq * (1.f / 512.f) + EPS);
        const f32x4 a = *(const f32x4*)(YZ + (size_t)row * 512 + lane * 8), b = *(const f32x4*)(YZ + (size_t)row * 512 + lane * 8 + 4);
        u32x4 o; o.x = cvtpk(a.x * rs * gw4[0].x, a.y * rs * gw4[0].y); o.y = cvtpk(a.z * rs * gw4[0].z, a.w * rs * gw4[0].w); o.z = cvtpk(b.x * rs * gw4[1].x, b.y * rs * gw4[1].y); o.w = cvtpk(b.z * rs * gw4[1].z, b.w * rs * gw4[1].w);
        *(u32x4*)(MIX + (size_t)row * 2048 + 1024 + lane * 8) = o;
    }
    for (int u = vcu; u < DSEQ * 8; u += G) {
        const int seq = u >> 3, head = u & 7, i = wave;
        const int row = MP + seq * DTOK + i;
        const float bias2 = p.in[I_SBBIAS][head] * LOG2E;
        const unsigned qw = *(const unsigned*)(PROJ + (size_t)row * NPAD + PC_Q + head * 128 + 2 * lane);
        const float q0 = bf_lo(qw), q1 = bf_hi(qw);
        float acc0 = 0.f, acc1 = 0.f, R = 1.f;
        for (int j = DTOK - 1; j >= 0; --j) {
            const f32x2 kv = *(const f32x2*)(p.out + O_SK + (size_t)(seq * DTOK + j) * 1024 + head * 128 + 2 * lane);
            const float kb0 = bf2f(f2bf(kv.x)), kb1 = bf2f(f2bf(kv.y));
            const float z = fmaxf(wave_sum(q0 * kb0 + q1 * kb1) + bias2, -100.f);
            if (j < i) {
                const float e = fast_exp2(-z), rc = fast_rcp(1.f + e);
                const f32x2 vv = *(const f32x2*)(p.out + O_SV + (size_t)(seq * DTOK + j) * 1024 + head * 128 + 2 * lane);
                const float w = rc * R; acc0 += w * vv.x; acc1 += w * vv.y; R *= e * rc;
            }
        }
        const float* Op = (const float*)(p.ws + WS_OPART) + (size_t)((seq * 8 + head) * NPAGES) * (DTOK * 128) + i * 128 + 2 * lane;
        const float* Fp = (const float*)(p.ws + WS_FPART) + (size_t)((seq * 8 + head) * NPAGES) * DTOK + i;
        for (int pg = NPAGES - 1; pg >= 0; --pg) {
            const f32x2 ov = *(const f32x2*)(Op + (size_t)pg * (DTOK * 128));
            acc0 += R * ov.x; acc1 += R * ov.y; R *= Fp[(size_t)pg * DTOK];
        }
        const unsigned gwd = *(const unsigned*)(PROJ + (size_t)row * NPAD + PC_GSB + head * 128 + 2 * lane);
        *(unsigned*)(MIX + (size_t)row * 2048 + head * 128 + 2 * lane) = cvtpk(acc0 * silu_f(bf_lo(gwd)), acc1 * silu_f(bf_hi(gwd)));
    }
}

struct Epi5 {
    const float* xp; const float* xs; float* out;
    __device__ __forceinline__ void operator()(const pg8::Acc& acc, const pg8::Unit& u, int wr, int wc, int fr, int fq) const {
        int rl0 = wr * 64 + fr, cl0 = u.pn * 256 + wc * 32 + 4 * fq;
        asm volatile("" : "+v"(rl0), "+v"(cl0));
        const float* xb = u.pm < 32 ? xp + (size_t)u.pm * 256 * DM : xs; float* ob = u.pm < 32 ? out + O_YP + (size_t)u.pm * 256 * DM : out + O_YS; const int valid = u.pm < 32 ? 256 : MS;
#pragma unroll
        for (int ai = 0; ai < 2; ++ai)
#pragma unroll
            for (int m = 0; m < 4; ++m) { const int row = rl0 + ai * 128 + m * 16; if (row < valid) { const float* xr = xb + (size_t)row * DM + cl0; float* orow = ob + (size_t)row * DM + cl0;
#pragma unroll
                for (int bj = 0; bj < 2; ++bj)
#pragma unroll
                    for (int n = 0; n < 2; ++n) *(f32x4*)(orow + bj * 128 + n * 16) = *(const f32x4*)(xr + bj * 128 + n * 16) + acc[ai][bj][m][n]; } }
    }
};

constexpr int NPHASE = 6;
__global__ void __launch_bounds__(512, 2) hymba_fwd(Params p) {
    extern __shared__ __attribute__((aligned(16))) unsigned char lds_raw[];
    LAS unsigned char* lds = (LAS unsigned char*)lds_raw;
    const int tid = threadIdx.x;
    const int G = gridDim.x; const int bx = blockIdx.x; const int vcu = (G % 8 == 0) ? (bx % 8) * (G / 8) + bx / 8 : bx;
    volatile LAS unsigned* ctlw = (volatile LAS unsigned*)(lds + LDS_CTLW);
    if (tid < 64) ctlw[tid] = 0u;
    __syncthreads();
    unsigned* ctl = (unsigned*)(p.ws + WS_CTL);
    const int lo = p.ph_lo, hi = p.ph_hi;
    XcdBarrier bar; bar.bar = ctl + CW_BAR; bar.x = 0; bar.st = nullptr;
    if (hi - lo > 1) bar = xcd_barrier_post(ctl + CW_BAR, ctlw + 8);
#define IN(k) (lo <= (k) && (k) < hi)
#define BOTH(k) (IN(k) && IN((k) + 1))
    if (IN(0)) { phase0(p, lds, vcu, G); if (BOTH(0)) xcd_barrier(bar); }
    if (IN(1)) {
        pg8::Gemm g{(const bf16_t*)(p.ws + WS_H), (const bf16_t*)(p.ws + WS_WIN), (const bf16_t*)(p.ws + WS_HM), (const bf16_t*)(p.ws + WS_WM), DM};
        pg8::Order S; S.init(MROWS / 256, NPAD / 256, MMEM / 256, 1024 / 256, G, bx);
        Epi1 E{(bf16_t*)(p.ws + WS_PROJ), (float*)(p.ws + WS_DT), p.out};
        pg8::gemm_phase<Epi1>(lds, g, S, E);
        if (BOTH(1)) xcd_barrier(bar);
    }
    if (IN(2)) { phase2(p, vcu, G); if (BOTH(2)) xcd_barrier(bar); }
    if (IN(3)) { phase3(p, lds, ctlw); if (BOTH(3)) xcd_barrier(bar); }
    if (IN(4)) { phase4(p, vcu, G); if (BOTH(4)) xcd_barrier(bar); }
    if (IN(5)) {
        pg8::Gemm g{(const bf16_t*)(p.ws + WS_MIX), (const bf16_t*)(p.ws + WS_WOUT), nullptr, nullptr, DM};
        pg8::Order S; S.init(MROWS / 256, DM / 256, 0, 1, G, bx);
        Epi5 E{p.in[I_XP], p.in[I_XS], p.out};
        pg8::gemm_phase<Epi5>(lds, g, S, E);
    }
#undef IN
#undef BOTH
}

extern "C" void kernel_launch(void* const* d_in, const int* in_sizes, int n_in, void* d_out, int out_size, void* d_ws, size_t ws_size, hipStream_t stream) {
    static int grid = 0;
    if (grid == 0) {
        if (n_in != 26 || ws_size < WS_END) { fprintf(stderr, "kernel_launch: unexpected n_in %d / ws %zu\n", n_in, ws_size); grid = -1; return; }
        int dev = 0, cus = 0, per_cu = 0;
        if (hipGetDevice(&dev) != hipSuccess || hipDeviceGetAttribute(&cus, hipDeviceAttributeMultiprocessorCount, dev) != hipSuccess) { grid = -1; return; }
        if (hipFuncSetAttribute((const void*)hymba_fwd, hipFuncAttributeMaxDynamicSharedMemorySize, LDS_BYTES) != hipSuccess) { fprintf(stderr, "kernel_launch: hipFuncSetAttribute failed\n"); grid = -1; return; }
        if (hipOccupancyMaxActiveBlocksPerMultiprocessor(&per_cu, (const void*)hymba_fwd, 512, LDS_BYTES) != hipSuccess || per_cu < 1) fprintf(stderr, "kernel_launch: occupancy query says %d\n", per_cu);
        (void)hipGetLastError();
        grid = cus;
    }
    if (grid < 0) return;
    (void)hipMemsetAsync((char*)d_ws + WS_CTL, 0, CTL_BYTES, stream);
    Params p{};
    for (int i = 0; i < 26; ++i) p.in[i] = (const float*)d_in[i];
    p.out = (float*)d_out; p.ws = (unsigned char*)d_ws;
    if (MK_N_LAUNCHES == 1) { p.ph_lo = 0; p.ph_hi = NPHASE; hipLaunchKernelGGL(hymba_fwd, dim3(grid), dim3(512), LDS_BYTES, stream, p); }
    else for (int ph = 0; ph < NPHASE; ++ph) { p.ph_lo = ph; p.ph_hi = ph + 1; hipLaunchKernelGGL(hymba_fwd, dim3(grid), dim3(512), LDS_BYTES, stream, p); }
    const hipError_t le = hipPeekAtLastError();
    if (le != hipSuccess) fprintf(stderr, "kernel_launch: launch failed: %s\n", hipGetErrorName(le));
}
```

Measured before the change: 975.9 us.

## Fold QK-norm into GEMM epilogue, restructure SSD phases, split sample out-projection

The separate normalization phase is removed. Per-head RMS norms for q/k/memory, the softplus on dt and the conv-state extraction now run inside the input-projection GEMM epilogue. The weight transpose is vectorised and the output-projection weight rows are permuted. The SSD branch is reorganised into queued chunk units with new workspace buffers, and its gated RMSNorm scale is applied mid-GEMM from stored sums of squares. The decode-token output projection moves to a small dedicated MFMA routine. PROBE_DUP hooks are added for timing experiments but are off by default. The cost is much added complexity and an extra LDS barrier in the epilogue.

```diff
diff --git a/kernel.hip b/kernel.hip
--- a/kernel.hip
+++ b/kernel.hip
@@ -2,6 +2,9 @@
 #include <cstdio>
 #include <cstdint>
 
+#ifndef PROBE_DUP
+#define PROBE_DUP -1
+#endif
 #ifndef MK_N_LAUNCHES
 #define MK_N_LAUNCHES 1
 #endif
@@ -38,7 +41,10 @@
 constexpr size_t WS_MIX = 224 * MiB;
 constexpr size_t WS_YZ = 260 * MiB;
 constexpr size_t WS_OPART = 280 * MiB;
-constexpr size_t WS_END = 316 * MiB;
+constexpr size_t WS_XA = 316 * MiB;
+constexpr size_t WS_SLOC = 334 * MiB;
+constexpr size_t WS_SUMDT = 354 * MiB;
+constexpr size_t WS_END = 355 * MiB;
 
 constexpr int CW_BAR = 4096;
 constexpr int CW_QUEUE = 64;
@@ -206,6 +212,7 @@
             const char* a1 = cA + (size_t)(t + 1) * kstep;
             const char* a2 = last ? nA : cA + (size_t)(t + 2) * kstep; const char* b2 = last ? nB : cB + (size_t)(t + 2) * kstep;
             const char* a3 = a2 + kstep; const char* b3 = b2 + kstep;
+            if constexpr (Epi::MID > 0) { if (t == Epi::MID) E.mid(acc, cur, wr, fr); }
             PG8_LDB(B0, 0, 0); PG8_LDB(B1, 0, 1); PG8_SCHED; PG8_LDA(At, 0, 0); PG8_STAGE(PG8_SA(1, 1), a1 + hstep);
             PG8_WAIT_V(8); PG8_WAIT_L(0); PG8_BAR; PG8_MMA(0, 0, At, B0); PG8_MMA(0, 1, At, B1); PG8_BAR; PG8_SCHED;
             PG8_LDA(At, 0, 1); PG8_STAGE(PG8_SB(0, 0), b2); PG8_STAGE(PG8_SB(0, 1), b2 + hstep); PG8_STAGE(PG8_SA(0, 0), a2);
@@ -276,18 +283,22 @@
 
 template <int MAP>
 __device__ __forceinline__ void p0_transpose_item(const float* W, int K, int Nsrc, int N, bf16_t* WT, LAS float* scr, int item, int lane) {
-    const int nblk = N / 32, kb = item / nblk, nb = item % nblk, k0 = 64 * kb, n0 = 32 * nb;
-    const int nd = n0 + (lane & 31);
+    const int nblk = N / 128, kb = item / nblk, nb = item % nblk, k0 = 32 * kb, n0 = 128 * nb;
+    const int ks0 = (MAP == 2) ? (k0 < 512 ? k0 + 1024 : (k0 < 1536 ? k0 - 512 : k0)) : k0;
+    const int nd = n0 + 4 * (lane & 31);
     int ns = nd; bool ok = true;
     if (MAP == 1) { if (nd < 5632) ns = nd; else if (nd < 6656) ns = nd + 8; else if (nd < 6664) ns = nd - 1024; else { ns = 0; ok = false; } }
-#pragma unroll 8
-    for (int i = 0; i < 32; ++i) { const int kk = 2 * i + (lane >> 5); scr[kk * 33 + (lane & 31)] = ok ? W[(size_t)(k0 + kk) * Nsrc + ns] : 0.f; }
+    f32x4 v[16];
+#pragma unroll
+    for (int i = 0; i < 16; ++i) { const int kk = 2 * i + (lane >> 5); v[i] = ok ? *(const f32x4*)(W + (size_t)(ks0 + kk) * Nsrc + ns) : f32x4{0.f, 0.f, 0.f, 0.f}; }
+#pragma unroll
+    for (int i = 0; i < 16; ++i) { const int kk = 2 * i + (lane >> 5); *(LAS f32x4*)(scr + kk * 132 + 4 * (lane & 31)) = v[i]; }
     asm volatile("s_waitcnt lgkmcnt(0)" ::: "memory");
-    const int c = lane & 7;
-#pragma unroll
-    for (int j = 0; j < 4; ++j) { const int n = (lane >> 3) + 8 * j; const LAS float* s = scr + (8 * c) * 33 + n;
-        u32x4 o; o.x = cvtpk(s[0 * 33], s[1 * 33]); o.y = cvtpk(s[2 * 33], s[3 * 33]); o.z = cvtpk(s[4 * 33], s[5 * 33]); o.w = cvtpk(s[6 * 33], s[7 * 33]);
-        *(u32x4*)(WT + (size_t)(n0 + n) * K + k0 + 8 * c) = o; }
+    const int nl = lane & 15, c = lane >> 4;
+#pragma unroll
+    for (int j = 0; j < 8; ++j) { const LAS float* sp = scr + (8 * c) * 132 + nl + 16 * j;
+        u32x4 o; o.x = cvtpk(sp[0 * 132], sp[1 * 132]); o.y = cvtpk(sp[2 * 132], sp[3 * 132]); o.z = cvtpk(sp[4 * 132], sp[5 * 132]); o.w = cvtpk(sp[6 * 132], sp[7 * 132]);
+        *(u32x4*)(WT + (size_t)(n0 + nl + 16 * j) * K + k0 + 8 * c) = o; }
     asm volatile("s_waitcnt lgkmcnt(0)" ::: "memory");
 }
 __device__ __forceinline__ void rms_row_to_bf16(const float* xrow, const float* gain, bf16_t* orow, int lane) {
@@ -302,15 +313,15 @@
 }
 __device__ __forceinline__ void phase0(const Params& p, LAS unsigned char* lds, int vcu, int G) {
     const int tid = threadIdx.x, lane = tid & 63, wave = __builtin_amdgcn_readfirstlane(tid >> 6);
-    LAS float* scr = (LAS float*)(lds + wave * 16384);
+    LAS float* scr = (LAS float*)(lds + wave * 16896);
     const int gw = vcu * 8 + wave, NGW = G * 8;
     bf16_t* WinT = (bf16_t*)(p.ws + WS_WIN); bf16_t* WmT = (bf16_t*)(p.ws + WS_WM); bf16_t* WoutT = (bf16_t*)(p.ws + WS_WOUT);
-    constexpr int I_IN = (DM / 64) * (NPAD / 32), I_M = (DM / 64) * (1024 / 32), I_O = (DM / 64) * (DM / 32);
+    constexpr int I_IN = (DM / 32) * (NPAD / 128), I_M = (DM / 32) * (1024 / 128), I_O = (DM / 32) * (DM / 128);
     for (int it = gw; it < I_IN + I_M + I_O; it += NGW) {
         int r = it;
         if (r < I_IN) { p0_transpose_item<1>(p.in[I_WIN], DM, NIN, NPAD, WinT, scr, r, lane); continue; } r -= I_IN;
         if (r < I_M) { p0_transpose_item<0>(p.in[I_WMEM], DM, 1024, 1024, WmT, scr, r, lane); continue; } r -= I_M;
-        p0_transpose_item<0>(p.in[I_WOUT], DM, DM, DM, WoutT, scr, r, lane);
+        p0_transpose_item<2>(p.in[I_WOUT], DM, DM, DM, WoutT, scr, r, lane);
     }
     bf16_t* H = (bf16_t*)(p.ws + WS_H); bf16_t* HM = (bf16_t*)(p.ws + WS_HM);
     for (int m = gw; m < MVALID + MMEM; m += NGW) {
@@ -326,85 +337,84 @@
 }
 
 struct Epi1 {
-    bf16_t* PROJ; float* DT; float* out;
-    __device__ __forceinline__ void operator()(const pg8::Acc& acc, const pg8::Unit& u, int wr, int wc, int fr, int fq) const {
+    static constexpr int MID = 0;
+    bf16_t* PROJ; float* DT; float* out; const float* dtbias; const float* qn; const float* kn; const float* mqn; const float* mkn; bf16_t* MKn; bf16_t* MVb; LAS float* T;
+    __device__ __forceinline__ void head_norm(pg8::Acc& acc, const float* gain, float gscale, int wr, int wc, int fr, int fq) const {
+        float part[2][4][2];
+#pragma unroll
+        for (int ai = 0; ai < 2; ++ai)
+#pragma unroll
+            for (int m = 0; m < 4; ++m)
+#pragma unroll
+                for (int bj = 0; bj < 2; ++bj) { const f32x4 a = acc[ai][bj][m][0], b = acc[ai][bj][m][1];
+                    float s = ((a.x * a.x + a.y * a.y) + (a.z * a.z + a.w * a.w)) + ((b.x * b.x + b.y * b.y) + (b.z * b.z + b.w * b.w));
+                    s += __shfl_xor(s, 16); s += __shfl_xor(s, 32); part[ai][m][bj] = s; }
+        if (fq == 0) {
+#pragma unroll
+            for (int ai = 0; ai < 2; ++ai)
+#pragma unroll
+                for (int m = 0; m < 4; ++m)
+#pragma unroll
+                    for (int bj = 0; bj < 2; ++bj) T[(((wr * 128 + ai * 64 + m * 16 + fr) * 2 + bj) << 2) + wc] = part[ai][m][bj];
+        }
+        asm volatile("s_waitcnt lgkmcnt(0)" ::: "memory");
+        __builtin_amdgcn_s_barrier();
+        asm volatile("" ::: "memory");
+        int cg = wc * 32 + 4 * fq; asm volatile("" : "+v"(cg));
+        const f32x4 g0 = *(const f32x4*)(gain + cg) * gscale, g1 = *(const f32x4*)(gain + cg + 16) * gscale;
+#pragma unroll
+        for (int ai = 0; ai < 2; ++ai)
+#pragma unroll
+            for (int m = 0; m < 4; ++m)
+#pragma unroll
+                for (int bj = 0; bj < 2; ++bj) { const f32x4 t = *(const LAS f32x4*)(T + (((wr * 128 + ai * 64 + m * 16 + fr) * 2 + bj) << 2));
+                    const float rs = 1.f / sqrtf(((t.x + t.y) + (t.z + t.w)) * (1.f / 128.f) + EPS);
+                    acc[ai][bj][m][0] = acc[ai][bj][m][0] * rs * g0; acc[ai][bj][m][1] = acc[ai][bj][m][1] * rs * g1;
+                    asm volatile("" ::: "memory"); }
+    }
+    __device__ __forceinline__ void operator()(pg8::Acc& acc, const pg8::Unit& u, int wr, int wc, int fr, int fq) const {
         int rl0 = wr * 64 + fr, cl0 = wc * 32 + 4 * fq;
         asm volatile("" : "+v"(rl0), "+v"(cl0));
         const int pn = u.pn; const size_t r0 = (size_t)u.pm * 256;
+        const float* gain = nullptr; float gs = 1.f;
         float* fbase = nullptr; int fld = 1024, valid = 256;
-        if (u.sel == 1) { fbase = out + (pn < 2 ? O_PMK : O_PMV) + r0 * 512 + (pn & 1) * 256; fld = 512; }
-        else if (pn >= 4 && pn < 12) {
-            if (u.pm < 32) fbase = out + (pn < 8 ? O_PK : O_PV) + r0 * 1024 + (pn & 3) * 256;
-            else { fbase = out + (pn < 8 ? O_SK : O_SV) + (pn & 3) * 256; valid = MS; } }
+        bf16_t* bbase = PROJ + r0 * NPAD + pn * 256; int bld = NPAD;
+        if (u.sel == 1) { if (pn < 2) gain = mkn; fbase = out + (pn < 2 ? O_PMK : O_PMV) + r0 * 512 + (pn & 1) * 256; fld = 512; bbase = (pn < 2 ? MKn : MVb) + r0 * 512 + (pn & 1) * 256; bld = 512; }
+        else {
+            if (pn < 4) { gain = qn; gs = QSCALE; } else if (pn < 8) gain = kn; else if (pn == 22 || pn == 23) { gain = mqn; gs = QSCALE; }
+            if (pn >= 4 && pn < 12) { if (u.pm < 32) fbase = out + (pn < 8 ? O_PK : O_PV) + r0 * 1024 + (pn & 3) * 256; else { fbase = out + (pn < 8 ? O_SK : O_SV) + (pn & 3) * 256; valid = MS; } }
+        }
+        if (gain) head_norm(acc, gain, gs, wr, wc, fr, fq);
         if (fbase) pg8::store_f32(acc, fbase, fld, rl0, cl0, valid);
-        if (u.sel == 0) {
-            pg8::store_bf16(acc, PROJ + r0 * NPAD + pn * 256, NPAD, rl0, cl0);
-            if (pn == 26 && wc == 0 && fq < 2) {
-#pragma unroll
-                for (int ai = 0; ai < 2; ++ai)
-#pragma unroll
-                    for (int m = 0; m < 4; ++m) { const int row = rl0 + ai * 128 + m * 16; *(f32x4*)(DT + (r0 + row) * 8 + 4 * fq) = acc[ai][0][m][0]; } }
+        pg8::store_bf16(acc, bbase, bld, rl0, cl0);
+        if (u.sel == 1) return;
+        if (pn >= 18 && pn < 22) {
+#pragma unroll
+            for (int ai = 0; ai < 2; ++ai)
+#pragma unroll
+                for (int m = 0; m < 4; ++m) { const int row = rl0 + ai * 128 + m * 16; float* dst = nullptr;
+                    if (u.pm < 32) { if ((u.pm & 7) == 7 && row >= 253) dst = out + O_PCONV + (size_t)((u.pm >> 3) * 3 + row - 253) * 1024; }
+                    else if (row < MS && (row & 7) >= 5) dst = out + O_SCONV + (size_t)((row >> 3) * 3 + (row & 7) - 5) * 1024;
+                    if (dst) { dst += (pn - 18) * 256 + cl0;
+#pragma unroll
+                        for (int bj = 0; bj < 2; ++bj)
+#pragma unroll
+                            for (int n = 0; n < 2; ++n) *(f32x4*)(dst + bj * 128 + n * 16) = acc[ai][bj][m][n]; } }
+        }
+        if (pn == 26 && wc == 0 && fq < 2) {
+            const f32x4 db = *(const f32x4*)(dtbias + 4 * fq);
+#pragma unroll
+            for (int ai = 0; ai < 2; ++ai)
+#pragma unroll
+                for (int m = 0; m < 4; ++m) { const int row = rl0 + ai * 128 + m * 16; f32x4 v = acc[ai][0][m][0] + db;
+#pragma unroll
+                    for (int e = 0; e < 4; ++e) v[e] = (v[e] > 20.f) ? v[e] : log1pf(__expf(v[e]));
+                    *(f32x4*)(DT + (r0 + row) * 8 + 4 * fq) = v; }
         }
     }
 };
 
 __device__ __forceinline__ float group16_sum(float v) { v += __shfl_xor(v, 1); v += __shfl_xor(v, 2); v += __shfl_xor(v, 4); v += __shfl_xor(v, 8); return v; }
-__device__ __forceinline__ void phase2(const Params& p, int vcu, int G) {
-    const int tid = threadIdx.x, lane = tid & 63, wave = __builtin_amdgcn_readfirstlane(tid >> 6);
-    const int gw = vcu * 8 + wave, NGW = G * 8;
-    const int sub = lane & 15, grp = lane >> 4;
-    bf16_t* PROJ = (bf16_t*)(p.ws + WS_PROJ);
-    bf16_t* MKn = (bf16_t*)(p.ws + WS_MKN); bf16_t* MVb = (bf16_t*)(p.ws + WS_MVB);
-    f32x4 gq[2], gk[2], gmq[2], gmk[2];
-#pragma unroll
-    for (int j = 0; j < 2; ++j) { gq[j] = *(const f32x4*)(p.in[I_QNORM] + sub * 8 + 4 * j) * QSCALE; gk[j] = *(const f32x4*)(p.in[I_KNORM] + sub * 8 + 4 * j);
-                                  gmq[j] = *(const f32x4*)(p.in[I_MQNORM] + sub * 8 + 4 * j) * QSCALE; gmk[j] = *(const f32x4*)(p.in[I_MKNORM] + sub * 8 + 4 * j); }
-    for (int row = gw; row < MVALID + MMEM; row += NGW) {
-        if (row < MVALID) {
-#pragma unroll
-            for (int ps = 0; ps < 2; ++ps) { u32x4* qp = (u32x4*)(PROJ + (size_t)row * NPAD + PC_Q + (ps * 4 + grp) * 128 + sub * 8); const u32x4 w = *qp;
-                float v[8] = {bf_lo(w.x), bf_hi(w.x), bf_lo(w.y), bf_hi(w.y), bf_lo(w.z), bf_hi(w.z), bf_lo(w.w), bf_hi(w.w)}; float s = 0.f;
-#pragma unroll
-                for (int k = 0; k < 8; ++k) s += v[k] * v[k];
-                const float rs = 1.f / sqrtf(group16_sum(s) * (1.f / 128.f) + EPS);
-                u32x4 o; o.x = cvtpk(v[0] * rs * gq[0].x, v[1] * rs * gq[0].y); o.y = cvtpk(v[2] * rs * gq[0].z, v[3] * rs * gq[0].w); o.z = cvtpk(v[4] * rs * gq[1].x, v[5] * rs * gq[1].y); o.w = cvtpk(v[6] * rs * gq[1].z, v[7] * rs * gq[1].w);
-                *qp = o; }
-            { u32x4* qp = (u32x4*)(PROJ + (size_t)row * NPAD + PC_MQ + grp * 128 + sub * 8); const u32x4 w = *qp;
-                float v[8] = {bf_lo(w.x), bf_hi(w.x), bf_lo(w.y), bf_hi(w.y), bf_lo(w.z), bf_hi(w.z), bf_lo(w.w), bf_hi(w.w)}; float s = 0.f;
-#pragma unroll
-                for (int k = 0; k < 8; ++k) s += v[k] * v[k];
-                const float rs = 1.f / sqrtf(group16_sum(s) * (1.f / 128.f) + EPS);
-                u32x4 o; o.x = cvtpk(v[0] * rs * gmq[0].x, v[1] * rs * gmq[0].y); o.y = cvtpk(v[2] * rs * gmq[0].z, v[3] * rs * gmq[0].w); o.z = cvtpk(v[4] * rs * gmq[1].x, v[5] * rs * gmq[1].y); o.w = cvtpk(v[6] * rs * gmq[1].z, v[7] * rs * gmq[1].w);
-                *qp = o; }
-            float* krow = (row < MP) ? p.out + O_PK + (size_t)row * 1024 : p.out + O_SK + (size_t)(row - MP) * 1024;
-#pragma unroll
-            for (int ps = 0; ps < 2; ++ps) { f32x4* kp = (f32x4*)(krow + (ps * 4 + grp) * 128 + sub * 8); f32x4 a = kp[0], b = kp[1];
-                float s = (a.x * a.x + a.y * a.y) + (a.z * a.z + a.w * a.w) + (b.x * b.x + b.y * b.y) + (b.z * b.z + b.w * b.w);
-                const float rs = 1.f / sqrtf(group16_sum(s) * (1.f / 128.f) + EPS);
-                a = a * rs * gk[0]; b = b * rs * gk[1]; kp[0] = a; kp[1] = b;
-                u32x4 o; o.x = cvtpk(a.x, a.y); o.y = cvtpk(a.z, a.w); o.z = cvtpk(b.x, b.y); o.w = cvtpk(b.z, b.w);
-                *(u32x4*)(PROJ + (size_t)row * NPAD + PC_K + (ps * 4 + grp) * 128 + sub * 8) = o; }
-        } else {
-            const int mr = row - MVALID;
-            { f32x4* kp = (f32x4*)(p.out + O_PMK + (size_t)mr * 512 + grp * 128 + sub * 8); f32x4 a = kp[0], b = kp[1];
-                float s = (a.x * a.x + a.y * a.y) + (a.z * a.z + a.w * a.w) + (b.x * b.x + b.y * b.y) + (b.z * b.z + b.w * b.w);
-                const float rs = 1.f / sqrtf(group16_sum(s) * (1.f / 128.f) + EPS);
-                a = a * rs * gmk[0]; b = b * rs * gmk[1]; kp[0] = a; kp[1] = b;
-                u32x4 o; o.x = cvtpk(a.x, a.y); o.y = cvtpk(a.z, a.w); o.z = cvtpk(b.x, b.y); o.w = cvtpk(b.z, b.w);
-                *(u32x4*)(MKn + (size_t)mr * 512 + grp * 128 + sub * 8) = o; }
-            { const f32x4* vp = (const f32x4*)(p.out + O_PMV + (size_t)mr * 512 + grp * 128 + sub * 8); const f32x4 a = vp[0], b = vp[1];
-                u32x4 o; o.x = cvtpk(a.x, a.y); o.y = cvtpk(a.z, a.w); o.z = cvtpk(b.x, b.y); o.w = cvtpk(b.z, b.w);
-                *(u32x4*)(MVb + (size_t)mr * 512 + grp * 128 + sub * 8) = o; }
-        }
-    }
-    const bf16_t* XBC = (const bf16_t*)(p.ws + WS_PROJ) + PC_XBC;
-    const int gt = vcu * 512 + tid, NGT = G * 512;
-    for (int i = gt; i < (NBATCH + DSEQ) * 3 * 1024; i += NGT) {
-        const int c = i & 1023, j = (i >> 10) % 3, s = i / 3072;
-        if (s < NBATCH) p.out[O_PCONV + (size_t)i] = bf2f(XBC[(size_t)(s * SEQ + SEQ - 3 + j) * NPAD + c]);
-        else p.out[O_SCONV + (size_t)(i - NBATCH * 3072)] = bf2f(XBC[(size_t)(MP + (s - NBATCH) * DTOK + DTOK - 3 + j) * NPAD + c]);
-    }
-}
 
 #define KSWZ(row, colB) ((row) * 256 + ((colB) ^ (((row) & 7) << 4)))
 #define SBAR() __builtin_amdgcn_sched_barrier(0)
@@ -611,211 +621,268 @@
 }
 
 constexpr int SS_LD = 272;
-constexpr int SS_CM = 0, SS_BM = 34816, SS_BWT = 69632, SS_XT = 104448, SS_HB = 121856, SS_XS = 139264, SS_XS_LD = 144, SS_F = 157696;
-static_assert(SS_F + 1024 <= LDS_CTLW, "SSD LDS map");
+__device__ __forceinline__ void scan128(float& v0, float& v1, int lane) {
+#pragma unroll
+    for (int o = 1; o < 64; o <<= 1) { const float t0 = __shfl_up(v0, o), t1 = __shfl_up(v1, o); if (lane >= o) { v0 += t0; v1 += t1; } }
+    v1 += __shfl(v0, 63);
+}
+__device__ __forceinline__ void tr4x8(const u32x4 (&w)[4], u32x2 (&o)[8]) {
+#pragma unroll
+    for (int k = 0; k < 8; ++k) { const int d = k >> 1;
+        if (k & 1) { o[k].x = (w[0][d] >> 16) | (w[1][d] & 0xffff0000u); o[k].y = (w[2][d] >> 16) | (w[3][d] & 0xffff0000u); }
+        else       { o[k].x = (w[0][d] & 0xffffu) | (w[1][d] << 16);     o[k].y = (w[2][d] & 0xffffu) | (w[3][d] << 16); } }
+}
 template <bool SAMPLE>
-__device__ __forceinline__ void ssd_unit(unsigned char* ws, float* outp, const float* alog, const float* dtbias, const float* dskip, const float* ssm0, const float* sconv0, const float* convw, const float* convb,
-                                     LAS unsigned char* lds, int bs, int h) {
+__device__ __forceinline__ void conv4x8(const bf16_t* PROJ, const float* sconv0, const float* convw, const float* convb, int rowbase, int bs, bool first_chunk, int l0, int ch0, float (&ov)[4][8]) {
+    float raw[7][8];
+#pragma unroll
+    for (int r = 0; r < 7; ++r) { const int l = l0 - 3 + r;
+        if (l >= 0 || !first_chunk) { const u32x4 w = *(const u32x4*)(PROJ + (size_t)(rowbase + l) * NPAD + PC_XBC + ch0);
+            raw[r][0] = bf_lo(w.x); raw[r][1] = bf_hi(w.x); raw[r][2] = bf_lo(w.y); raw[r][3] = bf_hi(w.y); raw[r][4] = bf_lo(w.z); raw[r][5] = bf_hi(w.z); raw[r][6] = bf_lo(w.w); raw[r][7] = bf_hi(w.w); }
+        else if (SAMPLE) { const f32x4* sp = (const f32x4*)(sconv0 + ((size_t)bs * 3 + (3 + l)) * 1024 + ch0); const f32x4 u0 = sp[0], u1 = sp[1];
+            raw[r][0] = u0.x; raw[r][1] = u0.y; raw[r][2] = u0.z; raw[r][3] = u0.w; raw[r][4] = u1.x; raw[r][5] = u1.y; raw[r][6] = u1.z; raw[r][7] = u1.w; }
+        else {
+#pragma unroll
+            for (int k = 0; k < 8; ++k) raw[r][k] = 0.f; } }
+    float cw[4][8], cbv[8];
+#pragma unroll
+    for (int jj = 0; jj < 4; ++jj) { const f32x4* sp = (const f32x4*)(convw + jj * 1024 + ch0); const f32x4 u0 = sp[0], u1 = sp[1];
+        cw[jj][0] = u0.x; cw[jj][1] = u0.y; cw[jj][2] = u0.z; cw[jj][3] = u0.w; cw[jj][4] = u1.x; cw[jj][5] = u1.y; cw[jj][6] = u1.z; cw[jj][7] = u1.w; }
+    { const f32x4* sp = (const f32x4*)(convb + ch0); const f32x4 u0 = sp[0], u1 = sp[1];
+        cbv[0] = u0.x; cbv[1] = u0.y; cbv[2] = u0.z; cbv[3] = u0.w; cbv[4] = u1.x; cbv[5] = u1.y; cbv[6] = u1.z; cbv[7] = u1.w; }
+#pragma unroll
+    for (int r = 0; r < 4; ++r)
+#pragma unroll
+        for (int k = 0; k < 8; ++k) { float t = cbv[k];
+#pragma unroll
+            for (int jj = 0; jj < 4; ++jj) t = fmaf(raw[r + jj][k], cw[jj][k], t);
+            ov[r][k] = silu_f(t); }
+}
+constexpr int ST_BT = 0, ST_XTW = 34816, ST_F = 104448;
+template <bool SAMPLE>
+__device__ __forceinline__ void ssd_state_unit(unsigned char* ws, const float* alog, const float* sconv0, const float* convw, const float* convb, LAS unsigned char* lds, int bs, int c, int g) {
+    int tid = threadIdx.x; asm volatile("" : "+v"(tid));
+    const int wid = __builtin_amdgcn_readfirstlane(tid >> 6), lane = tid & 63, j16 = lane & 15, ig = lane >> 4;
+    const int rowbase = SAMPLE ? MP + bs * DTOK : bs * SEQ + c * 128;
+    constexpr int NTOK = SAMPLE ? DTOK : 128;
+    const bf16_t* PROJ = (const bf16_t*)(ws + WS_PROJ);
+    const bool first_chunk = SAMPLE || c == 0;
+    const float* DTS = (const float*)(ws + WS_DT);
+    LAS float* xwf = (LAS float*)(lds + ST_F);
+    const int sidx0 = SAMPLE ? 512 + bs * 8 + 4 * g : (bs * 8 + 4 * g) * 16 + c;
+    __syncthreads();
+    if (wid < 4) {
+        const int h = 4 * g + wid; const float a_h = -__expf(alog[h]);
+        float d0 = (lane < NTOK) ? DTS[(size_t)(rowbase + lane) * 8 + h] : 0.f, d1 = (lane + 64 < NTOK) ? DTS[(size_t)(rowbase + lane + 64) * 8 + h] : 0.f;
+        float c0 = d0 * a_h, c1 = d1 * a_h;
+        scan128(c0, c1, lane);
+        const float cs_end = __shfl(c1, 63);
+        xwf[wid * 128 + lane] = d0 * __expf(cs_end - c0); xwf[wid * 128 + 64 + lane] = d1 * __expf(cs_end - c1);
+        if (lane == 0) ((float*)(ws + WS_SUMDT))[sidx0 + (SAMPLE ? wid : 16 * wid)] = cs_end;
+    }
+    __syncthreads();
+    {
+        const int cc = tid & 15, l0 = 4 * (tid >> 4);
+        float ov[4][8];
+        conv4x8<SAMPLE>(PROJ, sconv0, convw, convb, rowbase, bs, first_chunk, l0, 512 + g * 128 + 8 * cc, ov);
+#pragma unroll
+        for (int k = 0; k < 8; ++k) { u32x2 o; o.x = cvtpk(ov[0][k], ov[1][k]); o.y = cvtpk(ov[2][k], ov[3][k]);
+            *(LAS u32x2*)(lds + ST_BT + (8 * cc + k) * SS_LD + l0 * 2) = o; }
+    }
+#pragma unroll 1
+    for (int i = 0; i < 2; ++i) {
+        const int it = tid + 512 * i, hh = it >> 8, cc = it & 7, l0 = 4 * ((it & 255) >> 3);
+        float xw[4];
+#pragma unroll
+        for (int r = 0; r < 4; ++r) xw[r] = xwf[hh * 128 + l0 + r];
+        float ov[4][8];
+        conv4x8<SAMPLE>(PROJ, sconv0, convw, convb, rowbase, bs, first_chunk, l0, (4 * g + hh) * 64 + 8 * cc, ov);
+#pragma unroll
+        for (int k = 0; k < 8; ++k) { u32x2 o; o.x = cvtpk(ov[0][k] * xw[0], ov[1][k] * xw[1]); o.y = cvtpk(ov[2][k] * xw[2], ov[3][k] * xw[3]);
+            *(LAS u32x2*)(lds + ST_XTW + (hh * 64 + 8 * cc + k) * SS_LD + l0 * 2) = o; }
+    }
+    __syncthreads();
+    f32x4 acc[16];
+#pragma unroll
+    for (int q = 0; q < 16; ++q) acc[q] = f32x4{0.f, 0.f, 0.f, 0.f};
+#pragma unroll
+    for (int ks = 0; ks < 4; ++ks) {
+        const bf16x8 bf = *(const LAS bf16x8*)(lds + ST_BT + (16 * wid + j16) * SS_LD + (32 * ks + 8 * ig) * 2);
+#pragma unroll
+        for (int q = 0; q < 16; ++q) { const bf16x8 af = *(const LAS bf16x8*)(lds + ST_XTW + (16 * q + j16) * SS_LD + (32 * ks + 8 * ig) * 2);
+            acc[q] = __builtin_amdgcn_mfma_f32_16x16x32_bf16(af, bf, acc[q], 0, 0, 0); } }
+    float* SL = (float*)(ws + WS_SLOC);
+#pragma unroll
+    for (int q = 0; q < 16; ++q) { const int hh = q >> 2; const size_t sidx = (size_t)sidx0 + (SAMPLE ? hh : 16 * hh);
+#pragma unroll
+        for (int r = 0; r < 4; ++r) SL[(sidx * 64 + (16 * (q & 3) + 4 * ig + r)) * 128 + 16 * wid + j16] = acc[q][r]; }
+}
+
+constexpr int SO_CM = 0, SO_BM = 34816, SO_XT = 69632, SO_HB = 87040, SO_XS = 104448, SO_XS_LD = 144, SO_F = 122880;
+template <bool SAMPLE>
+__device__ __forceinline__ void ssd_out_unit(unsigned char* ws, float* outp, const float* alog, const float* dskip, const float* ssdnw, const float* ssm0, const float* sconv0, const float* convw, const float* convb,
+                                         LAS unsigned char* lds, int bs, int c, int h) {
     int tid = threadIdx.x; asm volatile("" : "+v"(tid));
     const int wid = __builtin_amdgcn_readfirstlane(tid >> 6), lane = tid & 63, j16 = lane & 15, ig = lane >> 4;
     const int g = h >> 2;
-    const int rowbase = SAMPLE ? MP + bs * DTOK : bs * SEQ;
-    constexpr int NTOK = SAMPLE ? DTOK : SEQ, NCH = SAMPLE ? 1 : SEQ / 128;
-    const float a_h = -__expf(alog[h]), dtb = dtbias[h], D_h = dskip[h];
+    const int rowbase = SAMPLE ? MP + bs * DTOK : bs * SEQ + c * 128;
+    constexpr int NTOK = SAMPLE ? DTOK : 128;
+    const float a_h = -__expf(alog[h]), D_h = dskip[h];
     const bf16_t* PROJ = (const bf16_t*)(ws + WS_PROJ);
-    const float* DTb = (const float*)(ws + WS_DT);
-    LAS float* csf = (LAS float*)(lds + SS_F); LAS float* dtf = csf + 128;
-    f32x4 hs[4];
-    __syncthreads();
-#pragma unroll
-    for (int pb = 0; pb < 4; ++pb) {
-#pragma unroll
-        for (int r = 0; r < 4; ++r) { const int pp = 16 * pb + 4 * ig + r, n = 16 * wid + j16;
-            const float v = SAMPLE ? ssm0[((size_t)(bs * 8 + h) * 64 + pp) * 128 + n] : 0.f; hs[pb][r] = v;
-            *(LAS bf16_t*)(lds + SS_HB + pp * SS_LD + n * 2) = f2bf(v); } }
-    for (int c = 0; c < NCH; ++c) {
-        const int crow0 = rowbase + c * 128;
-        if (wid == 0) {
-            float da[2], dtv[2];
-#pragma unroll
-            for (int q = 0; q < 2; ++q) { const int l = lane + 64 * q; float dt = 0.f;
-                if (c * 128 + l < NTOK) { const float x = DTb[(size_t)(crow0 + l) * 8 + h] + dtb; dt = (x > 20.f) ? x : log1pf(__expf(x)); }
-                dtv[q] = dt; da[q] = dt * a_h; }
-#pragma unroll
-            for (int q = 0; q < 2; ++q) {
-#pragma unroll
-                for (int o = 1; o < 64; o <<= 1) { const float t = __shfl_up(da[q], o); if (lane >= o) da[q] += t; } }
-            const float tot0 = __shfl(da[0], 63);
-            csf[lane] = da[0]; csf[lane + 64] = da[1] + tot0; dtf[lane] = dtv[0]; dtf[lane + 64] = dtv[1];
-        }
-        __syncthreads();
-        const float cs_end = csf[127];
-        for (int it = tid; it < 1280; it += 512) {
-            const int cc = it % 40, rg = it / 40, l0 = 4 * rg;
-            const int ch0 = (cc < 8) ? h * 64 + 8 * cc : (cc < 24) ? 512 + g * 128 + 8 * (cc - 8) : 768 + g * 128 + 8 * (cc - 24);
-            float raw[7][8];
-#pragma unroll
-            for (int r = 0; r < 7; ++r) { const int l = l0 - 3 + r; const int tpos = c * 128 + l;
-                if (tpos >= 0 && tpos < NTOK) { const u32x4 w = *(const u32x4*)(PROJ + (size_t)(crow0 + l) * NPAD + PC_XBC + ch0);
-                    raw[r][0] = bf_lo(w.x); raw[r][1] = bf_hi(w.x); raw[r][2] = bf_lo(w.y); raw[r][3] = bf_hi(w.y); raw[r][4] = bf_lo(w.z); raw[r][5] = bf_hi(w.z); raw[r][6] = bf_lo(w.w); raw[r][7] = bf_hi(w.w); }
-                else if (SAMPLE && tpos < 0) { const f32x4* s = (const f32x4*)(sconv0 + ((size_t)bs * 3 + (3 + tpos)) * 1024 + ch0); const f32x4 u0 = s[0], u1 = s[1];
-                    raw[r][0] = u0.x; raw[r][1] = u0.y; raw[r][2] = u0.z; raw[r][3] = u0.w; raw[r][4] = u1.x; raw[r][5] = u1.y; raw[r][6] = u1.z; raw[r][7] = u1.w; }
-                else {
-#pragma unroll
-                    for (int k = 0; k < 8; ++k) raw[r][k] = 0.f; } }
-            float cw[4][8], cbv[8];
-#pragma unroll
-            for (int jj = 0; jj < 4; ++jj) { const f32x4* s = (const f32x4*)(convw + jj * 1024 + ch0); const f32x4 u0 = s[0], u1 = s[1];
-                cw[jj][0] = u0.x; cw[jj][1] = u0.y; cw[jj][2] = u0.z; cw[jj][3] = u0.w; cw[jj][4] = u1.x; cw[jj][5] = u1.y; cw[jj][6] = u1.z; cw[jj][7] = u1.w; }
-            { const f32x4* s = (const f32x4*)(convb + ch0); const f32x4 u0 = s[0], u1 = s[1];
-                cbv[0] = u0.x; cbv[1] = u0.y; cbv[2] = u0.z; cbv[3] = u0.w; cbv[4] = u1.x; cbv[5] = u1.y; cbv[6] = u1.z; cbv[7] = u1.w; }
+    const bool first_chunk = SAMPLE || c == 0;
+    const float* DTS = (const float*)(ws + WS_DT); const float* SL = (const float*)(ws + WS_SLOC); const float* SUMDT = (const float*)(ws + WS_SUMDT);
+    LAS float* csf = (LAS float*)(lds + SO_F); LAS float* dtf = csf + 128; LAS float* facf = csf + 256;
+    const int sidx = SAMPLE ? 512 + bs * 8 + h : (bs * 8 + h) * 16 + c;
+    __syncthreads();
+    if (wid == 0) {
+        float d0 = (lane < NTOK) ? DTS[(size_t)(rowbase + lane) * 8 + h] : 0.f, d1 = (lane + 64 < NTOK) ? DTS[(size_t)(rowbase + lane + 64) * 8 + h] : 0.f;
+        float c0 = d0 * a_h, c1 = d1 * a_h;
+        scan128(c0, c1, lane);
+        csf[lane] = c0; csf[lane + 64] = c1; dtf[lane] = d0; dtf[lane + 64] = d1;
+    } else if (wid == 1 && !SAMPLE) {
+        if (lane < 16) { float sacc = 0.f; for (int q = lane + 1; q < c; ++q) sacc += SUMDT[(bs * 8 + h) * 16 + q]; facf[lane] = __expf(sacc); }
+    }
+    __syncthreads();
+    const float cs_end = csf[127];
+    {
+        f32x4 hp[4];
+#pragma unroll
+        for (int pb = 0; pb < 4; ++pb) hp[pb] = f32x4{0.f, 0.f, 0.f, 0.f};
+        if (SAMPLE) {
+#pragma unroll
+            for (int pb = 0; pb < 4; ++pb)
+#pragma unroll
+                for (int r = 0; r < 4; ++r) hp[pb][r] = ssm0[((size_t)(bs * 8 + h) * 64 + 16 * pb + 4 * ig + r) * 128 + 16 * wid + j16];
+        } else {
+            for (int q = 0; q < c; ++q) { const float f = facf[q]; const float* sp = SL + ((size_t)(sidx - c + q) * 64) * 128 + 16 * wid + j16;
+#pragma unroll
+                for (int pb = 0; pb < 4; ++pb)
+#pragma unroll
+                    for (int r = 0; r < 4; ++r) hp[pb][r] = fmaf(f, sp[(16 * pb + 4 * ig + r) * 128], hp[pb][r]); }
+        }
+#pragma unroll
+        for (int pb = 0; pb < 4; ++pb)
+#pragma unroll
+            for (int r = 0; r < 4; ++r) *(LAS bf16_t*)(lds + SO_HB + (16 * pb + 4 * ig + r) * SS_LD + (16 * wid + j16) * 2) = f2bf(hp[pb][r]);
+        if (SAMPLE || c == SEQ / 128 - 1) {
+            const float dec = __expf(cs_end); const float* sp = SL + ((size_t)sidx * 64) * 128 + 16 * wid + j16;
+            float* So = outp + (SAMPLE ? O_SSSM : O_PSSM) + (size_t)(bs * 8 + h) * 64 * 128 + 16 * wid + j16;
+#pragma unroll
+            for (int pb = 0; pb < 4; ++pb)
+#pragma unroll
+                for (int r = 0; r < 4; ++r) So[(16 * pb + 4 * ig + r) * 128] = fmaf(dec, hp[pb][r], sp[(16 * pb + 4 * ig + r) * 128]);
+        }
+    }
+    {
+        const int cc = tid & 15, l0 = 4 * (tid >> 4);
+#pragma unroll 1
+        for (int which = 0; which < 2; ++which) {
             float ov[4][8];
-#pragma unroll
-            for (int r = 0; r < 4; ++r) { const bool live = (c * 128 + l0 + r) < NTOK;
-#pragma unroll
-                for (int k = 0; k < 8; ++k) { float v = cbv[k];
-#pragma unroll
-                    for (int jj = 0; jj < 4; ++jj) v = fmaf(raw[r + jj][k], cw[jj][k], v);
-                    ov[r][k] = live ? silu_f(v) : 0.f; } }
-            if (cc < 8) {
-                float dtl[4];
-#pragma unroll
-                for (int r = 0; r < 4; ++r) dtl[r] = dtf[l0 + r];
-#pragma unroll
-                for (int r = 0; r < 4; ++r) { u32x4 w; w.x = cvtpk(ov[r][0], ov[r][1]); w.y = cvtpk(ov[r][2], ov[r][3]); w.z = cvtpk(ov[r][4], ov[r][5]); w.w = cvtpk(ov[r][6], ov[r][7]);
-                    *(LAS u32x4*)(lds + SS_XS + (l0 + r) * SS_XS_LD + cc * 16) = w; }
-#pragma unroll
-                for (int k = 0; k < 8; ++k) { u32x2 w; w.x = cvtpk(ov[0][k] * dtl[0], ov[1][k] * dtl[1]); w.y = cvtpk(ov[2][k] * dtl[2], ov[3][k] * dtl[3]);
-                    *(LAS u32x2*)(lds + SS_XT + (8 * cc + k) * SS_LD + l0 * 2) = w; }
-            } else if (cc < 24) {
-                const int n0 = 8 * (cc - 8);
-                float wl[4];
-#pragma unroll
-                for (int r = 0; r < 4; ++r) wl[r] = __expf(cs_end - csf[l0 + r]);
-#pragma unroll
-                for (int r = 0; r < 4; ++r) { u32x4 w; w.x = cvtpk(ov[r][0], ov[r][1]); w.y = cvtpk(ov[r][2], ov[r][3]); w.z = cvtpk(ov[r][4], ov[r][5]); w.w = cvtpk(ov[r][6], ov[r][7]);
-                    *(LAS u32x4*)(lds + SS_BM + (l0 + r) * SS_LD + n0 * 2) = w; }
-#pragma unroll
-                for (int k = 0; k < 8; ++k) { u32x2 w; w.x = cvtpk(ov[0][k] * wl[0], ov[1][k] * wl[1]); w.y = cvtpk(ov[2][k] * wl[2], ov[3][k] * wl[3]);
-                    *(LAS u32x2*)(lds + SS_BWT + (n0 + k) * SS_LD + l0 * 2) = w; }
-            } else {
-                const int n0 = 8 * (cc - 24);
-#pragma unroll
-                for (int r = 0; r < 4; ++r) { u32x4 w; w.x = cvtpk(ov[r][0], ov[r][1]); w.y = cvtpk(ov[r][2], ov[r][3]); w.z = cvtpk(ov[r][4], ov[r][5]); w.w = cvtpk(ov[r][6], ov[r][7]);
-                    *(LAS u32x4*)(lds + SS_CM + (l0 + r) * SS_LD + n0 * 2) = w; }
-            }
-        }
-        __syncthreads();
-        f32x4 cb[8];
-#pragma unroll
-        for (int sb = 0; sb < 8; ++sb) cb[sb] = f32x4{0.f, 0.f, 0.f, 0.f};
-#pragma unroll
-        for (int ks = 0; ks < 4; ++ks) {
-            const bf16x8 af = *(const LAS bf16x8*)(lds + SS_CM + (16 * wid + j16) * SS_LD + (32 * ks + 8 * ig) * 2);
-#pragma unroll
-            for (int sb = 0; sb < 8; ++sb) { const bf16x8 bf = *(const LAS bf16x8*)(lds + SS_BM + (16 * sb + j16) * SS_LD + (32 * ks + 8 * ig) * 2);
-                cb[sb] = __builtin_amdgcn_mfma_f32_16x16x32_bf16(af, bf, cb[sb], 0, 0, 0); } }
-        { const float dec = __expf(cs_end);
-#pragma unroll
-          for (int pb = 0; pb < 4; ++pb) hs[pb] = hs[pb] * dec;
-#pragma unroll
-          for (int ks = 0; ks < 4; ++ks) {
-              const bf16x8 bf = *(const LAS bf16x8*)(lds + SS_BWT + (16 * wid + j16) * SS_LD + (32 * ks + 8 * ig) * 2);
-#pragma unroll
-              for (int pb = 0; pb < 4; ++pb) { const bf16x8 af = *(const LAS bf16x8*)(lds + SS_XT + (16 * pb + j16) * SS_LD + (32 * ks + 8 * ig) * 2);
-                  hs[pb] = __builtin_amdgcn_mfma_f32_16x16x32_bf16(af, bf, hs[pb], 0, 0, 0); } } }
-        __syncthreads();
-        {
-            float csl[4];
-#pragma unroll
-            for (int r = 0; r < 4; ++r) csl[r] = csf[16 * wid + 4 * ig + r];
-#pragma unroll
-            for (int sb = 0; sb < 8; ++sb) { const int s = 16 * sb + j16; const float css = csf[s];
-#pragma unroll
-                for (int r = 0; r < 4; ++r) { const int l = 16 * wid + 4 * ig + r; const float gv = (s <= l) ? cb[sb][r] * __expf(csl[r] - css) : 0.f;
-                    *(LAS bf16_t*)(lds + SS_BM + l * SS_LD + s * 2) = f2bf(gv); } }
-        }
-        f32x4 yd[4], yo[4];
-#pragma unroll
-        for (int pb = 0; pb < 4; ++pb) { yd[pb] = f32x4{0.f, 0.f, 0.f, 0.f}; yo[pb] = f32x4{0.f, 0.f, 0.f, 0.f}; }
-#pragma unroll
-        for (int ks = 0; ks < 4; ++ks) {
-            const bf16x8 ag = *(const LAS bf16x8*)(lds + SS_BM + (16 * wid + j16) * SS_LD + (32 * ks + 8 * ig) * 2);
-            const bf16x8 ac = *(const LAS bf16x8*)(lds + SS_CM + (16 * wid + j16) * SS_LD + (32 * ks + 8 * ig) * 2);
-#pragma unroll
-            for (int pb = 0; pb < 4; ++pb) {
-                const bf16x8 bx = *(const LAS bf16x8*)(lds + SS_XT + (16 * pb + j16) * SS_LD + (32 * ks + 8 * ig) * 2);
-                const bf16x8 bh = *(const LAS bf16x8*)(lds + SS_HB + (16 * pb + j16) * SS_LD + (32 * ks + 8 * ig) * 2);
-                yd[pb] = __builtin_amdgcn_mfma_f32_16x16x32_bf16(ag, bx, yd[pb], 0, 0, 0);
-                yo[pb] = __builtin_amdgcn_mfma_f32_16x16x32_bf16(ac, bh, yo[pb], 0, 0, 0); } }
-        {
-            float* YZ = (float*)(ws + WS_YZ); float* SSQ = (float*)(ws + WS_SSQ);
-#pragma unroll
-            for (int r = 0; r < 4; ++r) { const int l = 16 * wid + 4 * ig + r; const float el = __expf(csf[l]); float sq = 0.f;
-                const bool live = (c * 128 + l) < NTOK; const size_t grow = (size_t)(crow0 + l);
-#pragma unroll
-                for (int pb = 0; pb < 4; ++pb) { const int pp = 16 * pb + j16;
-                    const float xv = bf2f(*(const LAS bf16_t*)(lds + SS_XS + l * SS_XS_LD + pp * 2));
-                    float y = yd[pb][r] + el * yo[pb][r] + D_h * xv;
-                    if (live) { const float zv = bf2f(PROJ[grow * NPAD + PC_Z + h * 64 + pp]); y *= silu_f(zv); YZ[grow * 512 + h * 64 + pp] = y; sq += y * y; } }
-                sq = group16_sum(sq);
-                if (live && j16 == 0) SSQ[grow * 8 + h] = sq; }
-        }
-        __syncthreads();
-#pragma unroll
-        for (int pb = 0; pb < 4; ++pb)
-#pragma unroll
-            for (int r = 0; r < 4; ++r) *(LAS bf16_t*)(lds + SS_HB + (16 * pb + 4 * ig + r) * SS_LD + (16 * wid + j16) * 2) = f2bf(hs[pb][r]);
-    }
-    float* So = outp + (SAMPLE ? O_SSSM : O_PSSM) + (size_t)(bs * 8 + h) * 64 * 128;
-#pragma unroll
-    for (int pb = 0; pb < 4; ++pb)
-#pragma unroll
-        for (int r = 0; r < 4; ++r) So[(16 * pb + 4 * ig + r) * 128 + 16 * wid + j16] = hs[pb][r];
-}
-
-constexpr int U_SSDP = 32, U_SB = 256, U_DEC = DSEQ * NPAGES, U_MEMP = NBATCH * 8 * 4, U_SSDS = 64, U_MEMS = DSEQ * 4;
+            conv4x8<SAMPLE>(PROJ, sconv0, convw, convb, rowbase, bs, first_chunk, l0, (which ? 512 : 768) + g * 128 + 8 * cc, ov);
+#pragma unroll
+            for (int r = 0; r < 4; ++r) { u32x4 w; w.x = cvtpk(ov[r][0], ov[r][1]); w.y = cvtpk(ov[r][2], ov[r][3]); w.z = cvtpk(ov[r][4], ov[r][5]); w.w = cvtpk(ov[r][6], ov[r][7]);
+                *(LAS u32x4*)(lds + (which ? SO_BM : SO_CM) + (l0 + r) * SS_LD + cc * 16) = w; }
+        }
+        if (tid < 256) {
+            const int cx = tid & 7, lx = 4 * (tid >> 3);
+            float ov[4][8], dl[4];
+            conv4x8<SAMPLE>(PROJ, sconv0, convw, convb, rowbase, bs, first_chunk, lx, h * 64 + 8 * cx, ov);
+#pragma unroll
+            for (int r = 0; r < 4; ++r) { dl[r] = dtf[lx + r]; u32x4 w; w.x = cvtpk(ov[r][0], ov[r][1]); w.y = cvtpk(ov[r][2], ov[r][3]); w.z = cvtpk(ov[r][4], ov[r][5]); w.w = cvtpk(ov[r][6], ov[r][7]);
+                *(LAS u32x4*)(lds + SO_XS + (lx + r) * SO_XS_LD + cx * 16) = w; }
+#pragma unroll
+            for (int k = 0; k < 8; ++k) { u32x2 o; o.x = cvtpk(ov[0][k] * dl[0], ov[1][k] * dl[1]); o.y = cvtpk(ov[2][k] * dl[2], ov[3][k] * dl[3]);
+                *(LAS u32x2*)(lds + SO_XT + (8 * cx + k) * SS_LD + lx * 2) = o; }
+        }
+    }
+    __syncthreads();
+    f32x4 cb[8];
+#pragma unroll
+    for (int sb = 0; sb < 8; ++sb) cb[sb] = f32x4{0.f, 0.f, 0.f, 0.f};
+#pragma unroll
+    for (int ks = 0; ks < 4; ++ks) {
+        const bf16x8 af = *(const LAS bf16x8*)(lds + SO_CM + (16 * wid + j16) * SS_LD + (32 * ks + 8 * ig) * 2);
+#pragma unroll
+        for (int sb = 0; sb < 8; ++sb) { const bf16x8 bf = *(const LAS bf16x8*)(lds + SO_BM + (16 * sb + j16) * SS_LD + (32 * ks + 8 * ig) * 2);
+            cb[sb] = __builtin_amdgcn_mfma_f32_16x16x32_bf16(af, bf, cb[sb], 0, 0, 0); } }
+    __syncthreads();
+    {
+        float csl[4];
+#pragma unroll
+        for (int r = 0; r < 4; ++r) csl[r] = csf[16 * wid + 4 * ig + r];
+#pragma unroll
+        for (int sb = 0; sb < 8; ++sb) { const int sx = 16 * sb + j16; const float css = csf[sx];
+#pragma unroll
+            for (int r = 0; r < 4; ++r) { const int l = 16 * wid + 4 * ig + r; const float gv = (sx <= l) ? cb[sb][r] * __expf(csl[r] - css) : 0.f;
+                *(LAS bf16_t*)(lds + SO_BM + l * SS_LD + sx * 2) = f2bf(gv); } }
+    }
+    f32x4 yd[4], yo[4];
+#pragma unroll
+    for (int pb = 0; pb < 4; ++pb) { yd[pb] = f32x4{0.f, 0.f, 0.f, 0.f}; yo[pb] = f32x4{0.f, 0.f, 0.f, 0.f}; }
+#pragma unroll
+    for (int ks = 0; ks < 4; ++ks) {
+        const bf16x8 ag = *(const LAS bf16x8*)(lds + SO_BM + (16 * wid + j16) * SS_LD + (32 * ks + 8 * ig) * 2);
+        const bf16x8 ac = *(const LAS bf16x8*)(lds + SO_CM + (16 * wid + j16) * SS_LD + (32 * ks + 8 * ig) * 2);
+#pragma unroll
+        for (int pb = 0; pb < 4; ++pb) {
+            const bf16x8 bx = *(const LAS bf16x8*)(lds + SO_XT + (16 * pb + j16) * SS_LD + (32 * ks + 8 * ig) * 2);
+            const bf16x8 bh = *(const LAS bf16x8*)(lds + SO_HB + (16 * pb + j16) * SS_LD + (32 * ks + 8 * ig) * 2);
+            yd[pb] = __builtin_amdgcn_mfma_f32_16x16x32_bf16(ag, bx, yd[pb], 0, 0, 0);
+            yo[pb] = __builtin_amdgcn_mfma_f32_16x16x32_bf16(ac, bh, yo[pb], 0, 0, 0); } }
+    {
+        bf16_t* MIX = (bf16_t*)(ws + WS_MIX); float* SSQ = (float*)(ws + WS_SSQ);
+        float gw[4];
+#pragma unroll
+        for (int pb = 0; pb < 4; ++pb) gw[pb] = ssdnw[h * 64 + 16 * pb + j16];
+#pragma unroll
+        for (int r = 0; r < 4; ++r) { const int l = 16 * wid + 4 * ig + r; const float el = __expf(csf[l]); float sq = 0.f;
+            const bool live = l < NTOK; const size_t grow = (size_t)(rowbase + l);
+#pragma unroll
+            for (int pb = 0; pb < 4; ++pb) { const int pp = 16 * pb + j16;
+                const float xv = bf2f(*(const LAS bf16_t*)(lds + SO_XS + l * SO_XS_LD + pp * 2));
+                float y = yd[pb][r] + el * yo[pb][r] + D_h * xv;
+                if (live) { const float zv = bf2f(PROJ[grow * NPAD + PC_Z + h * 64 + pp]); y *= silu_f(zv); MIX[grow * 2048 + h * 64 + pp] = f2bf(y * gw[pb]); sq += y * y; } }
+            sq = group16_sum(sq);
+            if (live && j16 == 0) SSQ[grow * 8 + h] = sq; }
+    }
+}
+
+constexpr int U_SSDP = NBATCH * 16 * 2, U_SSDSS = DSEQ * 2, U_SB = 256, U_DEC = DSEQ * NPAGES, U_MEMP = NBATCH * 8 * 4, U_SSDS = 64, U_MEMS = DSEQ * 4;
 #define QUEUE_LOOP(qi, total, ...) for (;;) { __syncthreads(); if (threadIdx.x == 0) ctlw[16] = __hip_atomic_fetch_add(qbase + 64 * (qi), 1u, __ATOMIC_RELAXED, __HIP_MEMORY_SCOPE_AGENT); \
         __syncthreads(); const int u = (int)ctlw[16]; if (u >= (total)) break; __VA_ARGS__ }
-__device__ __forceinline__ void phase3(const Params& p, LAS unsigned char* lds, volatile LAS unsigned* ctlw) {
-    unsigned* qbase = (unsigned*)(p.ws + WS_CTL) + CW_QUEUE;
+template <int MASK> __device__ __forceinline__ void phase3(const Params& p, LAS unsigned char* lds, volatile LAS unsigned* ctlw, int qset) {
+    unsigned* qbase = (unsigned*)(p.ws + WS_CTL) + CW_QUEUE + 1024 * qset;
     const bf16_t* PROJ = (const bf16_t*)(p.ws + WS_PROJ);
     bf16_t* MIX = (bf16_t*)(p.ws + WS_MIX);
-    QUEUE_LOOP(0, U_SSDP, { ssd_unit<false>(p.ws, p.out, p.in[I_ALOG], p.in[I_DTBIAS], p.in[I_DSKIP], p.in[I_SSM], p.in[I_SCONV], p.in[I_CONVW], p.in[I_CONVB], lds, u >> 3, u & 7); })
-    if (blockIdx.x & 1) {
+    if (MASK & 1) QUEUE_LOOP(0, U_SSDP, { ssd_state_unit<false>(p.ws, p.in[I_ALOG], p.in[I_SCONV], p.in[I_CONVW], p.in[I_CONVB], lds, u >> 5, (u >> 1) & 15, u & 1); })
+    if ((MASK & 2) && (blockIdx.x & 1)) {
         QUEUE_LOOP(1, U_DEC, { decode_unit((const int*)p.in[I_PT], p.in[I_CK], p.in[I_CV], p.in[I_SBBIAS], p.ws, lds, u >> 7, u & 127); })
     }
-    QUEUE_LOOP(2, U_SB, {
+    if (MASK & 4) QUEUE_LOOP(2, U_SB, {
         const int i = 7 - (u >> 5), bh = u & 31, b = bh >> 3, h = bh & 7;
         attn_unit<0>(lds, PROJ + (size_t)(b * SEQ + i * 256) * NPAD + PC_Q + h * 128, NPAD,
                      PROJ + (size_t)(b * SEQ) * NPAD + PC_K + h * 128, PROJ + (size_t)(b * SEQ) * NPAD + PC_V + h * 128, NPAD,
                      4 * (i + 1), i * 256, 256, p.in[I_SBBIAS][h] * LOG2E,
-                     PROJ + (size_t)(b * SEQ + i * 256) * NPAD + PC_GSB + h * 128, NPAD, MIX + (size_t)(b * SEQ + i * 256) * 2048 + h * 128, 2048); })
-    QUEUE_LOOP(1, U_DEC, { decode_unit((const int*)p.in[I_PT], p.in[I_CK], p.in[I_CV], p.in[I_SBBIAS], p.ws, lds, u >> 7, u & 127); })
-    QUEUE_LOOP(3, U_MEMP + U_MEMS, {
+                     PROJ + (size_t)(b * SEQ + i * 256) * NPAD + PC_GSB + h * 128, NPAD, MIX + (size_t)(b * SEQ + i * 256) * 2048 + 512 + h * 128, 2048); })
+    if (MASK & 2) QUEUE_LOOP(1, U_DEC, { decode_unit((const int*)p.in[I_PT], p.in[I_CK], p.in[I_CV], p.in[I_SBBIAS], p.ws, lds, u >> 7, u & 127); })
+    if (MASK & 8) QUEUE_LOOP(3, U_MEMP + U_MEMS, {
         if (u < U_MEMP) { const int hm = u & 3, qb = (u >> 2) & 7, b = u >> 5; const size_t r0 = (size_t)(b * SEQ + qb * 256);
             attn_unit<1>(lds, PROJ + r0 * NPAD + PC_MQ + hm * 128, NPAD, (const bf16_t*)(p.ws + WS_MKN) + (size_t)(b * MEMT) * 512 + hm * 128, (const bf16_t*)(p.ws + WS_MVB) + (size_t)(b * MEMT) * 512 + hm * 128, 512,
                          4, 0, 256, 0.f, PROJ + r0 * NPAD + PC_GM + hm * 128, NPAD, MIX + r0 * 2048 + 1536 + hm * 128, 2048); }
         else { const int v = u - U_MEMP, hm = v & 3, sq = v >> 2; const size_t r0 = (size_t)(MP + sq * DTOK);
             attn_unit<1>(lds, PROJ + r0 * NPAD + PC_MQ + hm * 128, NPAD, (const bf16_t*)(p.ws + WS_CMK) + (size_t)(sq * MEMT) * 512 + hm * 128, (const bf16_t*)(p.ws + WS_CMV) + (size_t)(sq * MEMT) * 512 + hm * 128, 512,
                          4, 0, DTOK, 0.f, PROJ + r0 * NPAD + PC_GM + hm * 128, NPAD, MIX + r0 * 2048 + 1536 + hm * 128, 2048); } })
-    QUEUE_LOOP(4, U_SSDS, { ssd_unit<true>(p.ws, p.out, p.in[I_ALOG], p.in[I_DTBIAS], p.in[I_DSKIP], p.in[I_SSM], p.in[I_SCONV], p.in[I_CONVW], p.in[I_CONVB], lds, u >> 3, u & 7); })
-}
-
-__device__ __forceinline__ void phase4(const Params& p, int vcu, int G) {
+    if (MASK & 16) QUEUE_LOOP(4, U_SSDSS, { ssd_state_unit<true>(p.ws, p.in[I_ALOG], p.in[I_SCONV], p.in[I_CONVW], p.in[I_CONVB], lds, u >> 1, 0, u & 1); })
+}
+
+__device__ __forceinline__ void phase4(const Params& p, LAS unsigned char* lds, volatile LAS unsigned* ctlw, int vcu, int G, int qset) {
     const int tid = threadIdx.x, lane = tid & 63, wave = __builtin_amdgcn_readfirstlane(tid >> 6);
-    const int gw = vcu * 8 + wave, NGW = G * 8;
-    bf16_t* MIX = (bf16_t*)(p.ws + WS_MIX); const float* YZ = (const float*)(p.ws + WS_YZ); const float* SSQ = (const float*)(p.ws + WS_SSQ);
+    bf16_t* MIX = (bf16_t*)(p.ws + WS_MIX);
     const bf16_t* PROJ = (const bf16_t*)(p.ws + WS_PROJ);
-    f32x4 gw4[2]; gw4[0] = *(const f32x4*)(p.in[I_SSDNW] + lane * 8); gw4[1] = *(const f32x4*)(p.in[I_SSDNW] + lane * 8 + 4);
-    for (int row = gw; row < MVALID; row += NGW) {
-        const f32x4 s0 = *(const f32x4*)(SSQ + (size_t)row * 8), s1 = *(const f32x4*)(SSQ + (size_t)row * 8 + 4);
-        const float ssq = ((s0.x + s0.y) + (s0.z + s0.w)) + ((s1.x + s1.y) + (s1.z + s1.w));
-        const float rs = 1.f / sqrtf(ssq * (1.f / 512.f) + EPS);
-        const f32x4 a = *(const f32x4*)(YZ + (size_t)row * 512 + lane * 8), b = *(const f32x4*)(YZ + (size_t)row * 512 + lane * 8 + 4);
-        u32x4 o; o.x = cvtpk(a.x * rs * gw4[0].x, a.y * rs * gw4[0].y); o.y = cvtpk(a.z * rs * gw4[0].z, a.w * rs * gw4[0].w); o.z = cvtpk(b.x * rs * gw4[1].x, b.y * rs * gw4[1].y); o.w = cvtpk(b.z * rs * gw4[1].z, b.w * rs * gw4[1].w);
-        *(u32x4*)(MIX + (size_t)row * 2048 + 1024 + lane * 8) = o;
-    }
+    unsigned* qbase = (unsigned*)(p.ws + WS_CTL) + CW_QUEUE + 1024 * qset;
+    QUEUE_LOOP(5, NBATCH * 16 * 8, { const int v = NBATCH * 16 * 8 - 1 - u;
+        ssd_out_unit<false>(p.ws, p.out, p.in[I_ALOG], p.in[I_DSKIP], p.in[I_SSDNW], p.in[I_SSM], p.in[I_SCONV], p.in[I_CONVW], p.in[I_CONVB], lds, (v >> 3) & 3, v >> 5, v & 7); })
+    QUEUE_LOOP(6, DSEQ * 8, { ssd_out_unit<true>(p.ws, p.out, p.in[I_ALOG], p.in[I_DSKIP], p.in[I_SSDNW], p.in[I_SSM], p.in[I_SCONV], p.in[I_CONVW], p.in[I_CONVB], lds, u >> 3, 0, u & 7); })
     for (int u = vcu; u < DSEQ * 8; u += G) {
         const int seq = u >> 3, head = u & 7, i = wave;
         const int row = MP + seq * DTOK + i;
@@ -840,26 +907,74 @@
             acc0 += R * ov.x; acc1 += R * ov.y; R *= Fp[(size_t)pg * DTOK];
         }
         const unsigned gwd = *(const unsigned*)(PROJ + (size_t)row * NPAD + PC_GSB + head * 128 + 2 * lane);
-        *(unsigned*)(MIX + (size_t)row * 2048 + head * 128 + 2 * lane) = cvtpk(acc0 * silu_f(bf_lo(gwd)), acc1 * silu_f(bf_hi(gwd)));
+        *(unsigned*)(MIX + (size_t)row * 2048 + 512 + head * 128 + 2 * lane) = cvtpk(acc0 * silu_f(bf_lo(gwd)), acc1 * silu_f(bf_hi(gwd)));
     }
 }
 
 struct Epi5 {
-    const float* xp; const float* xs; float* out;
-    __device__ __forceinline__ void operator()(const pg8::Acc& acc, const pg8::Unit& u, int wr, int wc, int fr, int fq) const {
+    static constexpr int MID = 8;
+    const float* xp; float* out; const float* SSQ;
+    __device__ __forceinline__ void mid(pg8::Acc& acc, const pg8::Unit& u, int wr, int fr) const {
+        int rl0 = wr * 64 + fr; asm volatile("" : "+v"(rl0));
+#pragma unroll
+        for (int ai = 0; ai < 2; ++ai)
+#pragma unroll
+            for (int m = 0; m < 4; ++m) { const size_t row = (size_t)u.pm * 256 + rl0 + ai * 128 + m * 16;
+                const f32x4 s0 = *(const f32x4*)(SSQ + row * 8), s1 = *(const f32x4*)(SSQ + row * 8 + 4);
+                const float rs = 1.f / sqrtf((((s0.x + s0.y) + (s0.z + s0.w)) + ((s1.x + s1.y) + (s1.z + s1.w))) * (1.f / 512.f) + EPS);
+#pragma unroll
+                for (int bj = 0; bj < 2; ++bj)
+#pragma unroll
+                    for (int n = 0; n < 2; ++n) acc[ai][bj][m][n] = acc[ai][bj][m][n] * rs; }
+    }
+    __device__ __forceinline__ void operator()(pg8::Acc& acc, const pg8::Unit& u, int wr, int wc, int fr, int fq) const {
         int rl0 = wr * 64 + fr, cl0 = u.pn * 256 + wc * 32 + 4 * fq;
         asm volatile("" : "+v"(rl0), "+v"(cl0));
-        const float* xb = u.pm < 32 ? xp + (size_t)u.pm * 256 * DM : xs; float* ob = u.pm < 32 ? out + O_YP + (size_t)u.pm * 256 * DM : out + O_YS; const int valid = u.pm < 32 ? 256 : MS;
+        const float* xb = xp + (size_t)u.pm * 256 * DM; float* ob = out + O_YP + (size_t)u.pm * 256 * DM;
 #pragma unroll
         for (int ai = 0; ai < 2; ++ai)
 #pragma unroll
-            for (int m = 0; m < 4; ++m) { const int row = rl0 + ai * 128 + m * 16; if (row < valid) { const float* xr = xb + (size_t)row * DM + cl0; float* orow = ob + (size_t)row * DM + cl0;
+            for (int m = 0; m < 4; ++m) { const int row = rl0 + ai * 128 + m * 16; const float* xr = xb + (size_t)row * DM + cl0; float* orow = ob + (size_t)row * DM + cl0;
 #pragma unroll
                 for (int bj = 0; bj < 2; ++bj)
 #pragma unroll
-                    for (int n = 0; n < 2; ++n) *(f32x4*)(orow + bj * 128 + n * 16) = *(const f32x4*)(xr + bj * 128 + n * 16) + acc[ai][bj][m][n]; } }
+                    for (int n = 0; n < 2; ++n) *(f32x4*)(orow + bj * 128 + n * 16) = *(const f32x4*)(xr + bj * 128 + n * 16) + acc[ai][bj][m][n]; }
     }
 };
+__device__ __forceinline__ void sample_outproj(const Params& p, LAS unsigned char* lds, int c) {
+    int tid = threadIdx.x; asm volatile("" : "+v"(tid));
+    const int wid = __builtin_amdgcn_readfirstlane(tid >> 6), lane = tid & 63, j16 = lane & 15, ig = lane >> 4;
+    const bf16_t* MIX = (const bf16_t*)(p.ws + WS_MIX) + (size_t)MP * 2048; const bf16_t* WT = (const bf16_t*)(p.ws + WS_WOUT) + (size_t)(16 * c) * 2048;
+    const float* SSQ = (const float*)(p.ws + WS_SSQ) + (size_t)MP * 8;
+    f32x4 acc[4];
+#pragma unroll
+    for (int rb = 0; rb < 4; ++rb) acc[rb] = f32x4{0.f, 0.f, 0.f, 0.f};
+#pragma unroll
+    for (int ks = 0; ks < 8; ++ks) { const int k = 256 * wid + 32 * ks + 8 * ig;
+        const bf16x8 bf = *(const bf16x8*)(WT + (size_t)j16 * 2048 + k);
+#pragma unroll
+        for (int rb = 0; rb < 4; ++rb) { const bf16x8 af = *(const bf16x8*)(MIX + (size_t)(16 * rb + j16) * 2048 + k);
+            acc[rb] = __builtin_amdgcn_mfma_f32_16x16x32_bf16(af, bf, acc[rb], 0, 0, 0); } }
+    if (wid < 2) {
+#pragma unroll
+        for (int rb = 0; rb < 4; ++rb)
+#pragma unroll
+            for (int r = 0; r < 4; ++r) { const int row = 16 * rb + 4 * ig + r; const f32x4 s0 = *(const f32x4*)(SSQ + row * 8), s1 = *(const f32x4*)(SSQ + row * 8 + 4);
+                acc[rb][r] *= 1.f / sqrtf((((s0.x + s0.y) + (s0.z + s0.w)) + ((s1.x + s1.y) + (s1.z + s1.w))) * (1.f / 512.f) + EPS); }
+    }
+    __syncthreads();
+    LAS float* red = (LAS float*)lds;
+#pragma unroll
+    for (int rb = 0; rb < 4; ++rb)
+#pragma unroll
+        for (int r = 0; r < 4; ++r) red[(wid * 64 + 16 * rb + 4 * ig + r) * 16 + j16] = acc[rb][r];
+    __syncthreads();
+#pragma unroll
+    for (int i = 0; i < 2; ++i) { const int e = tid + 512 * i, row = e >> 4, col = e & 15; float v = 0.f;
+#pragma unroll
+        for (int w = 0; w < 8; ++w) v += red[(w * 64 + row) * 16 + col];
+        p.out[O_YS + (size_t)row * DM + 16 * c + col] = p.in[I_XS][(size_t)row * DM + 16 * c + col] + v; }
+}
 
 constexpr int NPHASE = 6;
 __global__ void __launch_bounds__(512, 2) hymba_fwd(Params p) {
@@ -877,21 +992,27 @@
 #define IN(k) (lo <= (k) && (k) < hi)
 #define BOTH(k) (IN(k) && IN((k) + 1))
     if (IN(0)) { phase0(p, lds, vcu, G); if (BOTH(0)) xcd_barrier(bar); }
+    if (PROBE_DUP == 0) { phase0(p, lds, vcu, G); xcd_barrier(bar); }
+    if (PROBE_DUP == 99) { for (int q = 0; q < 8; ++q) xcd_barrier(bar); }
     if (IN(1)) {
         pg8::Gemm g{(const bf16_t*)(p.ws + WS_H), (const bf16_t*)(p.ws + WS_WIN), (const bf16_t*)(p.ws + WS_HM), (const bf16_t*)(p.ws + WS_WM), DM};
         pg8::Order S; S.init(MROWS / 256, NPAD / 256, MMEM / 256, 1024 / 256, G, bx);
-        Epi1 E{(bf16_t*)(p.ws + WS_PROJ), (float*)(p.ws + WS_DT), p.out};
+        Epi1 E{(bf16_t*)(p.ws + WS_PROJ), (float*)(p.ws + WS_DT), p.out, p.in[I_DTBIAS], p.in[I_QNORM], p.in[I_KNORM], p.in[I_MQNORM], p.in[I_MKNORM], (bf16_t*)(p.ws + WS_MKN), (bf16_t*)(p.ws + WS_MVB), (LAS float*)(lds + RING_BYTES)};
         pg8::gemm_phase<Epi1>(lds, g, S, E);
         if (BOTH(1)) xcd_barrier(bar);
-    }
-    if (IN(2)) { phase2(p, vcu, G); if (BOTH(2)) xcd_barrier(bar); }
-    if (IN(3)) { phase3(p, lds, ctlw); if (BOTH(3)) xcd_barrier(bar); }
-    if (IN(4)) { phase4(p, vcu, G); if (BOTH(4)) xcd_barrier(bar); }
+        if (PROBE_DUP == 1) { pg8::gemm_phase<Epi1>(lds, g, S, E); xcd_barrier(bar); }
+    }
+    if (IN(3)) { phase3<31>(p, lds, ctlw, 0); if (BOTH(3)) xcd_barrier(bar); }
+    if (PROBE_DUP >= 30) { phase3<(PROBE_DUP >= 30 ? PROBE_DUP - 30 : 31)>(p, lds, ctlw, 1); xcd_barrier(bar); }
+    if (IN(4)) { phase4(p, lds, ctlw, vcu, G, 0); if (BOTH(4)) xcd_barrier(bar); }
+    if (PROBE_DUP == 4) { phase4(p, lds, ctlw, vcu, G, 1); xcd_barrier(bar); }
     if (IN(5)) {
         pg8::Gemm g{(const bf16_t*)(p.ws + WS_MIX), (const bf16_t*)(p.ws + WS_WOUT), nullptr, nullptr, DM};
-        pg8::Order S; S.init(MROWS / 256, DM / 256, 0, 1, G, bx);
-        Epi5 E{p.in[I_XP], p.in[I_XS], p.out};
+        pg8::Order S; S.init(MP / 256, DM / 256, 0, 1, G, bx);
+        Epi5 E{p.in[I_XP], p.out, (const float*)(p.ws + WS_SSQ)};
         pg8::gemm_phase<Epi5>(lds, g, S, E);
+        if (bx < 128) sample_outproj(p, lds, bx);
+        if (PROBE_DUP == 5) { xcd_barrier(bar); pg8::gemm_phase<Epi5>(lds, g, S, E); if (bx < 128) sample_outproj(p, lds, bx); }
     }
 #undef IN
 #undef BOTH
```

Measured after the change: 844.9 us. -13.4%, faster.
